# Optimization experiments

Hardware: AMD Instinct MI355X
Metric: run time of the kernel (lower is better)

Reference implementation:

```python
"""Hybrid bidirectional encoder trunk (4 layers) applied to two request batches with shared weights.

Even layers: one combined input projection feeds two parallel head groups, a bidirectional S5
diagonal complex state-space mixer (32 groups of 16 channels, 64 complex states per group) and a
bidirectional RWKV-7 time mixer (8 heads of 64). Each branch is multiplied by its own SiLU gate
path, the branches are concatenated and sent through one output projection.
Odd layers: windowed (+-128) grouped-query attention with per-head sink logit, ALiBi distance
penalty and QK RMS-norm, evaluated in banded 128-query blocks, with a SiLU gate path.
Every layer: x <- x + mixer(RMSNorm(x)).

Inputs:  x_prompt (BATCH, SEQ, D_MODEL), x_sample (DEC_BATCH, DEC_SEQ, D_MODEL), weights.
Outputs: (y_prompt (BATCH, SEQ, D_MODEL), y_sample (DEC_BATCH, DEC_SEQ, D_MODEL)).
"""
import math
import jax, jax.numpy as jnp
from jax import lax

D_MODEL = 1024
BATCH = 4
SEQ = 8192
DEPTH = 4
DEC_BATCH = 1
DEC_SEQ = 16384

N_EVEN = (DEPTH + 1) // 2
N_ODD = DEPTH // 2
EPS = 1e-6
F32 = jnp.float32

S5_WIDTH = D_MODEL // 2
S5_GROUP = 16
S5_GROUPS = S5_WIDTH // S5_GROUP
S5_STATE = 64
DT_MIN = 1e-3
DT_MAX = 1e-1

RW_WIDTH = D_MODEL // 2
RW_HEAD = 64
RW_HEADS = RW_WIDTH // RW_HEAD
RW_LORA_W = 64
RW_LORA_A = 64
RW_LN_EPS = 64e-5
RW_SHIFTED = 3 * RW_WIDTH + RW_LORA_W + RW_LORA_A

EVEN_IN = 2 * S5_WIDTH + RW_SHIFTED + RW_WIDTH
EVEN_MIX = S5_WIDTH + RW_WIDTH

AT_HEADS = 16
AT_KV_HEADS = 4
AT_GROUP = AT_HEADS // AT_KV_HEADS
AT_HEAD_DIM = D_MODEL // AT_HEADS
AT_WINDOW = 128
AT_BLOCK = 128
AT_WIDTH = AT_HEADS * AT_HEAD_DIM
AT_KV_WIDTH = AT_KV_HEADS * AT_HEAD_DIM
ODD_IN = 2 * AT_WIDTH + 2 * AT_KV_WIDTH
NEG_INF = -1e30


def rms_norm(x, g):
    xf = x.astype(F32)
    y = xf * lax.rsqrt(jnp.mean(xf * xf, axis=-1, keepdims=True) + EPS)
    return (y * g.astype(F32)).astype(x.dtype)


def _complex_affine_op(c1, c2):
    a1r, a1i, b1r, b1i = c1
    a2r, a2i, b2r, b2i = c2
    return (a2r * a1r - a2i * a1i,
            a2r * a1i + a2i * a1r,
            a2r * b1r - a2i * b1i + b2r,
            a2r * b1i + a2i * b1r + b2i)


def s5_direction(u, a_re, a_im, log_dt, b_re, b_im, c_re, c_im, reverse):
    dt = jnp.exp(log_dt.astype(F32))[:, None]
    ar = a_re.astype(F32)
    ai = a_im.astype(F32)
    mag = jnp.exp(ar * dt)
    lr = mag * jnp.cos(ai * dt)
    li = mag * jnp.sin(ai * dt)
    den = ar * ar + ai * ai
    nr = lr - 1.0
    qr = (nr * ar + li * ai) / den
    qi = (li * ar - nr * ai) / den
    br = b_re.astype(F32)
    bi = b_im.astype(F32)
    bbr = qr[..., None] * br - qi[..., None] * bi
    bbi = qr[..., None] * bi + qi[..., None] * br
    hr = jnp.einsum('blgc,gnc->blgn', u, bbr)
    hi = jnp.einsum('blgc,gnc->blgn', u, bbi)
    shp = hr.shape
    _, _, hr, hi = lax.associative_scan(
        _complex_affine_op,
        (jnp.broadcast_to(lr, shp), jnp.broadcast_to(li, shp), hr, hi),
        reverse=reverse, axis=1)
    return (jnp.einsum('blgn,gcn->blgc', hr, c_re.astype(F32))
            - jnp.einsum('blgn,gcn->blgc', hi, c_im.astype(F32)))


def s5_branch(u, z, p):
    B, L, _ = u.shape
    uf = u.astype(F32)
    ug = uf.reshape(B, L, S5_GROUPS, S5_GROUP)
    y = (s5_direction(ug, p['s5_a_re'][0], p['s5_a_im'][0], p['s5_log_dt'][0],
                      p['s5_b_re'][0], p['s5_b_im'][0], p['s5_c_re'][0], p['s5_c_im'][0], False)
         + s5_direction(ug, p['s5_a_re'][1], p['s5_a_im'][1], p['s5_log_dt'][1],
                        p['s5_b_re'][1], p['s5_b_im'][1], p['s5_c_re'][1], p['s5_c_im'][1], True))
    y = y.reshape(B, L, S5_WIDTH) + p['s5_d'].astype(F32) * uf
    y = jax.nn.gelu(y)
    y = y * jax.nn.sigmoid(y @ p['s5_glu_w'].astype(F32) + p['s5_glu_b'].astype(F32))
    return y * jax.nn.silu(z.astype(F32))


def centred_shift(x, mu):
    xp = jnp.pad(x, ((0, 0), (1, 1), (0, 0)))
    nb = 0.5 * (xp[:, :-2] + xp[:, 2:])
    return x + mu * (nb - x)


def rwkv_scan(r, w, k, v, kk, b, reverse):
    Bsz, H, N = r.shape[1:]

    def step(S, inp):
        r_t, w_t, k_t, v_t, kk_t, b_t = inp
        sa = -jnp.einsum('bhvk,bhk->bhv', S, kk_t)
        S = (S * w_t[:, :, None, :] + sa[..., None] * b_t[:, :, None, :]
             + v_t[..., None] * k_t[:, :, None, :])
        return S, jnp.einsum('bhvk,bhk->bhv', S, r_t)

    S0 = jnp.zeros((Bsz, H, N, N), F32)
    _, y = lax.scan(step, S0, (r, w, k, v, kk, b), reverse=reverse)
    return y


def rwkv_branch(h, z, p):
    B, L, _ = h.shape
    h = centred_shift(h.astype(F32), p['rw_mu'].astype(F32))
    r, k, v, lw, la = jnp.split(h, [RW_WIDTH, 2 * RW_WIDTH, 3 * RW_WIDTH,
                                    3 * RW_WIDTH + RW_LORA_W], axis=-1)
    a = jax.nn.sigmoid(p['rw_a0'].astype(F32) + la @ p['rw_a_up'].astype(F32))
    tw = jnp.tanh(lw)

    def decay(d):
        wl = -jax.nn.softplus(-(p['rw_w0'][d].astype(F32) + tw @ p['rw_w_up'][d].astype(F32))) - 0.5
        return jnp.exp(-jnp.exp(wl))

    heads = lambda t: t.reshape(B, L, RW_HEADS, RW_HEAD)
    kk = heads(k * p['rw_k_k'].astype(F32))
    kk = kk / jnp.maximum(jnp.sqrt(jnp.sum(kk * kk, axis=-1, keepdims=True)), 1e-12)
    k = k * (1.0 + (a - 1.0) * p['rw_k_a'].astype(F32))
    rh, kh, vh, ah = heads(r), heads(k), heads(v), heads(a)
    tm = lambda t: jnp.swapaxes(t, 0, 1)
    R, K, V, KK, BB = tm(rh), tm(kh), tm(vh), tm(kk), tm(kk * ah)
    y = (rwkv_scan(R, tm(heads(decay(0))), K, V, KK, BB, False)
         + rwkv_scan(R, tm(heads(decay(1))), K, V, KK, BB, True))
    y = tm(y)
    mean = jnp.mean(y, axis=-1, keepdims=True)
    var = jnp.mean(jnp.square(y - mean), axis=-1, keepdims=True)
    y = ((y - mean) * lax.rsqrt(var + RW_LN_EPS)).reshape(B, L, RW_WIDTH)
    y = y * p['rw_ln_g'].astype(F32) + p['rw_ln_b'].astype(F32)
    bonus = jnp.sum(rh * kh * p['rw_r_k'].astype(F32), axis=-1, keepdims=True) * vh
    y = y + bonus.reshape(B, L, RW_WIDTH)
    return y * jax.nn.silu(z.astype(F32))


def alibi_slopes():
    return jnp.exp2(-8.0 * jnp.arange(1, AT_HEADS + 1, dtype=F32) / AT_HEADS)


def rms_head(t, g):
    tf = t.astype(F32)
    return tf * lax.rsqrt(jnp.mean(tf * tf, axis=-1, keepdims=True) + EPS) * g.astype(F32)


def attn_branch(h, p):
    B, L, _ = h.shape
    q, k, v, z = jnp.split(h, [AT_WIDTH, AT_WIDTH + AT_KV_WIDTH,
                               AT_WIDTH + 2 * AT_KV_WIDTH], axis=-1)
    q = rms_head(q.reshape(B, L, AT_HEADS, AT_HEAD_DIM), p['at_q_norm']) * (AT_HEAD_DIM ** -0.5)
    k = rms_head(k.reshape(B, L, AT_KV_HEADS, AT_HEAD_DIM), p['at_k_norm'])
    v = v.reshape(B, L, AT_KV_HEADS, AT_HEAD_DIM).astype(F32)
    nb = L // AT_BLOCK
    qb = q.reshape(B, nb, AT_BLOCK, AT_KV_HEADS, AT_GROUP, AT_HEAD_DIM).transpose(1, 0, 2, 3, 4, 5)

    def band(t):
        tp = jnp.pad(t, ((0, 0), (AT_BLOCK, AT_BLOCK), (0, 0), (0, 0)))
        tp = tp.reshape(B, nb + 2, AT_BLOCK, AT_KV_HEADS, AT_HEAD_DIM)
        w = jnp.concatenate([tp[:, :-2], tp[:, 1:-1], tp[:, 2:]], axis=2)
        return jnp.swapaxes(w, 0, 1)

    kb, vb = band(k), band(v)
    rel = AT_BLOCK + jnp.arange(AT_BLOCK)[:, None] - jnp.arange(3 * AT_BLOCK)[None, :]
    in_win = jnp.abs(rel) <= AT_WINDOW
    slopes = alibi_slopes().reshape(AT_KV_HEADS, AT_GROUP)
    bias = -slopes[:, :, None, None] * jnp.abs(rel).astype(F32)
    sink = p['at_sink'].astype(F32).reshape(1, AT_KV_HEADS, AT_GROUP, 1)

    def block(args):
        i, qi, ki, vi = args
        s_pos = (i - 1) * AT_BLOCK + jnp.arange(3 * AT_BLOCK)
        valid = in_win & ((s_pos >= 0) & (s_pos < L))[None, :]
        s = jnp.einsum('bqkgd,bskd->bkgqs', qi, ki) + bias
        s = jnp.where(valid, s, NEG_INF)
        m = jnp.maximum(jnp.max(s, axis=-1), sink)
        pr = jnp.exp(s - m[..., None])
        den = jnp.sum(pr, axis=-1) + jnp.exp(sink - m)
        o = jnp.einsum('bkgqs,bskd->bqkgd', pr, vi)
        return o / jnp.transpose(den, (0, 3, 1, 2))[..., None]

    o = lax.map(block, (jnp.arange(nb), qb, kb, vb))
    o = o.transpose(1, 0, 2, 3, 4, 5).reshape(B, L, AT_WIDTH)
    return o * jax.nn.silu(z.astype(F32))


def even_layer(x, p):
    h = rms_norm(x, p['norm'])
    proj = h @ p['w_in']
    u, z_s5, h_rw, z_rw = jnp.split(
        proj, [S5_WIDTH, 2 * S5_WIDTH, 2 * S5_WIDTH + RW_SHIFTED], axis=-1)
    ya = s5_branch(u, z_s5, p)
    yb = rwkv_branch(h_rw, z_rw, p)
    y = jnp.concatenate([ya, yb], axis=-1).astype(x.dtype) @ p['w_out']
    return x + y.astype(x.dtype)


def odd_layer(x, p):
    h = rms_norm(x, p['norm'])
    o = attn_branch(h @ p['w_in'], p)
    return x + (o.astype(x.dtype) @ p['w_out']).astype(x.dtype)


def setup_inputs(seed: int = 0) -> dict:
    key = jax.random.key(seed)
    ks = iter(jax.random.split(key, 40))
    nrm = lambda shape, scale: scale * jax.random.normal(next(ks), shape, F32)
    NE, NO, G, N = N_EVEN, N_ODD, S5_GROUPS, S5_STATE
    a_im_base = jnp.pi * jnp.arange(N, dtype=F32)
    return {
        'x_prompt': nrm((BATCH, SEQ, D_MODEL), 1.0),
        'x_sample': nrm((DEC_BATCH, DEC_SEQ, D_MODEL), 1.0),
        'ev_norm': 1.0 + nrm((NE, D_MODEL), 0.02),
        'ev_w_in': nrm((NE, D_MODEL, EVEN_IN), D_MODEL ** -0.5),
        's5_a_re': -0.5 + nrm((NE, 2, G, N), 0.01),
        's5_a_im': a_im_base + nrm((NE, 2, G, N), 0.01),
        's5_log_dt': jax.random.uniform(next(ks), (NE, 2, G), F32,
                                        math.log(DT_MIN), math.log(DT_MAX)),
        's5_b_re': nrm((NE, 2, G, N, S5_GROUP), (2 * S5_GROUP) ** -0.5),
        's5_b_im': nrm((NE, 2, G, N, S5_GROUP), (2 * S5_GROUP) ** -0.5),
        's5_c_re': nrm((NE, 2, G, S5_GROUP, N), (2 * N) ** -0.5),
        's5_c_im': nrm((NE, 2, G, S5_GROUP, N), (2 * N) ** -0.5),
        's5_d': nrm((NE, S5_WIDTH), 1.0),
        's5_glu_w': nrm((NE, S5_WIDTH, S5_WIDTH), S5_WIDTH ** -0.5),
        's5_glu_b': nrm((NE, S5_WIDTH), 0.01),
        'rw_mu': jax.random.uniform(next(ks), (NE, RW_SHIFTED), F32),
        'rw_w0': jax.random.uniform(next(ks), (NE, 2, RW_WIDTH), F32, -6.0, -1.0),
        'rw_w_up': nrm((NE, 2, RW_LORA_W, RW_WIDTH), 0.05),
        'rw_a0': nrm((NE, RW_WIDTH), 0.1),
        'rw_a_up': nrm((NE, RW_LORA_A, RW_WIDTH), 0.05),
        'rw_k_k': 0.85 + nrm((NE, RW_WIDTH), 0.02),
        'rw_k_a': 1.0 + nrm((NE, RW_WIDTH), 0.02),
        'rw_r_k': nrm((NE, RW_HEADS, RW_HEAD), 0.1),
        'rw_ln_g': 1.0 + nrm((NE, RW_WIDTH), 0.02),
        'rw_ln_b': nrm((NE, RW_WIDTH), 0.01),
        'ev_w_out': nrm((NE, EVEN_MIX, D_MODEL), EVEN_MIX ** -0.5),
        'od_norm': 1.0 + nrm((NO, D_MODEL), 0.02),
        'od_w_in': nrm((NO, D_MODEL, ODD_IN), D_MODEL ** -0.5),
        'at_q_norm': 1.0 + nrm((NO, AT_HEAD_DIM), 0.02),
        'at_k_norm': 1.0 + nrm((NO, AT_HEAD_DIM), 0.02),
        'at_sink': nrm((NO, AT_HEADS), 1.0),
        'od_w_out': nrm((NO, AT_WIDTH, D_MODEL), AT_WIDTH ** -0.5),
    }


def reference(x_prompt, x_sample, ev_norm, ev_w_in, s5_a_re, s5_a_im, s5_log_dt,
              s5_b_re, s5_b_im, s5_c_re, s5_c_im, s5_d, s5_glu_w, s5_glu_b,
              rw_mu, rw_w0, rw_w_up, rw_a0, rw_a_up, rw_k_k, rw_k_a, rw_r_k,
              rw_ln_g, rw_ln_b, ev_w_out, od_norm, od_w_in, at_q_norm, at_k_norm,
              at_sink, od_w_out):
    ev = {'norm': ev_norm, 'w_in': ev_w_in, 's5_a_re': s5_a_re, 's5_a_im': s5_a_im,
          's5_log_dt': s5_log_dt, 's5_b_re': s5_b_re, 's5_b_im': s5_b_im,
          's5_c_re': s5_c_re, 's5_c_im': s5_c_im, 's5_d': s5_d, 's5_glu_w': s5_glu_w,
          's5_glu_b': s5_glu_b, 'rw_mu': rw_mu, 'rw_w0': rw_w0, 'rw_w_up': rw_w_up,
          'rw_a0': rw_a0, 'rw_a_up': rw_a_up, 'rw_k_k': rw_k_k, 'rw_k_a': rw_k_a,
          'rw_r_k': rw_r_k, 'rw_ln_g': rw_ln_g, 'rw_ln_b': rw_ln_b, 'w_out': ev_w_out}
    od = {'norm': od_norm, 'w_in': od_w_in, 'at_q_norm': at_q_norm,
          'at_k_norm': at_k_norm, 'at_sink': at_sink, 'w_out': od_w_out}

    def trunk(x):
        for layer in range(DEPTH):
            j = layer // 2
            if layer % 2 == 0:
                x = even_layer(x, {n: a[j] for n, a in ev.items()})
            else:
                x = odd_layer(x, {n: a[j] for n, a in od.items()})
        return x

    y_prompt = trunk(x_prompt)
    y_sample = trunk(x_sample)
    return (y_prompt, y_sample)
```

## Files before the change

kernel.hip:

```cpp
#include <hip/hip_runtime.h>
#include <cstdio>
#include <cstdint>

#define GAS __attribute__((address_space(1)))
#define LAS __attribute__((address_space(3)))
typedef unsigned short bf16_t;
typedef short bf16x8 __attribute__((ext_vector_type(8)));
typedef float f32x4 __attribute__((ext_vector_type(4)));
typedef float f32x2 __attribute__((ext_vector_type(2)));
typedef float f32x16 __attribute__((ext_vector_type(16)));
typedef unsigned u32x4 __attribute__((ext_vector_type(4)));
typedef unsigned u32x2 __attribute__((ext_vector_type(2)));
typedef __bf16 bf16x2_t __attribute__((ext_vector_type(2)));
typedef GAS unsigned gu32;
typedef short v4i16_t __attribute__((ext_vector_type(4)));

constexpr int T = 49152;
constexpr int TP = 32768;
constexpr int DM = 1024;
constexpr int NINST = T / 16;
constexpr int EV_N = 3328;
constexpr int PRW_LD = 2304;
constexpr int OD_N = 2560;

constexpr size_t MiB = 1u << 20;
constexpr size_t WS_CTL = 0, CTL_ZERO_BYTES = 1 * MiB;
constexpr size_t WS_WIN = 1 * MiB;
constexpr size_t WS_WOUT = 8 * MiB;
constexpr size_t WS_WGLU = 10 * MiB;
constexpr size_t WS_BMAT = 11 * MiB;
constexpr size_t WS_W2 = 15 * MiB;
constexpr size_t WS_A = 24 * MiB;
constexpr size_t WS_UH = 120 * MiB;
constexpr size_t WS_ZS5 = 216 * MiB;
constexpr size_t WS_PRW = 264 * MiB;
constexpr size_t WS_LORA = 23 * MiB;
constexpr size_t WS_RWH = 480 * MiB;
constexpr size_t WS_END = 504 * MiB;

constexpr int CW_BAR = 4096;

__device__ __forceinline__ unsigned f2bf(float f) { unsigned u = __builtin_bit_cast(unsigned, f); return (u + 0x7fffu + ((u >> 16) & 1u)) >> 16; }
__device__ __forceinline__ unsigned pk2(float lo, float hi) { f32x2 v = {lo, hi}; bf16x2_t b = __builtin_convertvector(v, bf16x2_t); return __builtin_bit_cast(unsigned, b); }
__device__ __forceinline__ float bf2f(unsigned short u) { return __builtin_bit_cast(float, (unsigned)u << 16); }
__device__ __forceinline__ float bflo(unsigned u) { return __builtin_bit_cast(float, u << 16); }
__device__ __forceinline__ float bfhi(unsigned u) { return __builtin_bit_cast(float, u & 0xffff0000u); }
__device__ __forceinline__ float sigmoidf_(float v) { return __builtin_amdgcn_rcpf(1.0f + __expf(-v)); }
__device__ __forceinline__ float siluf_(float v) { return v * sigmoidf_(v); }
__device__ __forceinline__ float gelu_tanh(float x) { const float u = 0.7978845608028654f * (x + 0.044715f * x * x * x); return x * sigmoidf_(2.0f * u); }
template <int CTRL> __device__ __forceinline__ float dpp_f(float x) { return __builtin_bit_cast(float, __builtin_amdgcn_update_dpp(0, __builtin_bit_cast(int, x), CTRL, 0xf, 0xf, true)); }
__device__ __forceinline__ float wave_sum_fast(float x) {
    x += dpp_f<0xB1>(x); x += dpp_f<0x4E>(x); x += dpp_f<0x141>(x); x += dpp_f<0x140>(x);
    return (__builtin_bit_cast(float, __builtin_amdgcn_readlane(__builtin_bit_cast(int, x), 0)) + __builtin_bit_cast(float, __builtin_amdgcn_readlane(__builtin_bit_cast(int, x), 16)))
         + (__builtin_bit_cast(float, __builtin_amdgcn_readlane(__builtin_bit_cast(int, x), 32)) + __builtin_bit_cast(float, __builtin_amdgcn_readlane(__builtin_bit_cast(int, x), 48)));
}
__device__ __forceinline__ float reduce8(float x) { x += dpp_f<0xB1>(x); x += dpp_f<0x4E>(x); x += dpp_f<0x141>(x); return x; }
__device__ __forceinline__ void unpack8(const u32x4 w, float (&f)[8]) {
    f[0] = bflo(w.x); f[1] = bfhi(w.x); f[2] = bflo(w.y); f[3] = bfhi(w.y); f[4] = bflo(w.z); f[5] = bfhi(w.z); f[6] = bflo(w.w); f[7] = bfhi(w.w);
}
__device__ __forceinline__ u32x4 pack8(const float (&f)[8]) { u32x4 w; w.x = pk2(f[0], f[1]); w.y = pk2(f[2], f[3]); w.z = pk2(f[4], f[5]); w.w = pk2(f[6], f[7]); return w; }

namespace pg8 {
constexpr int BM = 256, BK = 64, HALF = 128, HTB = HALF * BK * 2, STAGE_BYTES = 8 * HTB, NXCD = 8, WGM = 8;
__host__ __device__ __forceinline__ int lds_byte(int r, int c) { const int st = (r >> 4) * 2 + (c >> 5), rr = r & 15, cc = c & 31, ob = rr * 64 + cc * 2; return st * 1024 + (ob ^ (((ob >> 9) & 1) << 5)); }
__host__ __device__ __forceinline__ void stage_rc(int b, int& R, int& C) { const int st = b / 1024, sb = b % 1024, swz = sb ^ (((sb >> 9) & 1) << 5); R = (st >> 1) * 16 + swz / 64; C = (st & 1) * 32 + (swz % 64) / 2; }
__host__ __device__ __forceinline__ int perm32(int rho) { const int n = rho >> 4, i = rho & 15; return 8 * (i >> 2) + 4 * n + (i & 3); }

struct Unit { int pm, pn, pb; };
struct Gemm { const bf16_t* A; const bf16_t* Bt; int K, lda, ldb; };

struct StaticOrder {
    int nM, nN, nwg, G, c;
    __device__ void init(int M, int N, int G_, int c_) { nM = M / BM; nN = N / BM; nwg = nM * nN; G = G_; c = c_; }
    __device__ bool next(int i, Unit& u) const {
        const long L = (long)i * G + c; if (L >= nwg) return false;
        int wgid = (int)L; { const int q = nwg / NXCD, r = nwg % NXCD, xcd = wgid % NXCD, off = wgid / NXCD; wgid = (xcd < r ? xcd * (q + 1) : r * (q + 1) + (xcd - r) * q) + off; }
        const int nig = WGM * nN, gid = wgid / nig, fm = gid * WGM, gsz = (nM - fm) < WGM ? (nM - fm) : WGM;
        u.pm = fm + ((wgid % nig) % gsz); u.pn = (wgid % nig) / gsz; u.pb = u.pn; return true;
    }
};
struct SpanOrder : StaticOrder {
    int base, stride, cnt;
    __device__ bool next(int i, Unit& u) const { if (i >= cnt) return false; StaticOrder t = *this; t.G = 1; t.c = base + i * stride; return t.StaticOrder::next(0, u); }
};
struct GroupedOrder {
    int nM, per, G, c;
    __device__ void init(int nM_, int per_, int G_, int c_) { nM = nM_; per = per_; G = G_; c = c_; }
    __device__ bool next(int i, Unit& u) const { const int L = i * G + c; if (L >= nM) return false; u.pm = L; u.pn = 0; u.pb = L / per; return true; }
};

template <class T> __device__ __forceinline__ void acc_zero(T& acc) {
#pragma unroll
    for (int a = 0; a < 2; ++a)
#pragma unroll
        for (int b = 0; b < 2; ++b)
#pragma unroll
            for (int m = 0; m < 4; ++m)
#pragma unroll
                for (int n = 0; n < 2; ++n) acc[a][b][m][n] = (f32x4){0.f, 0.f, 0.f, 0.f}; }
struct EpiBf16 {
    static constexpr bool PERM = true;
    bf16_t* O; int ldc;
    __device__ __forceinline__ void init(f32x4 (&acc)[2][2][4][2], const Unit&, int, int, int, int) const { acc_zero(acc); }
    __device__ __forceinline__ void operator()(const f32x4 (&acc)[2][2][4][2], const Unit& u, int wr, int wc, int fr, int fq) const {
        const int row0 = u.pm * BM + wr * 64 + fr, col0 = u.pn * BM + wc * 32 + 8 * fq;
#pragma unroll
        for (int ai = 0; ai < 2; ++ai)
#pragma unroll
            for (int m = 0; m < 4; ++m) { bf16_t* rowp = O + (size_t)(row0 + ai * HALF + m * 16) * ldc + col0;
#pragma unroll
                for (int bj = 0; bj < 2; ++bj) { const f32x4 v0 = acc[ai][bj][m][0], v1 = acc[ai][bj][m][1];
                    u32x4 w; w.x = pk2(v0[0], v0[1]); w.y = pk2(v0[2], v0[3]); w.z = pk2(v1[0], v1[1]); w.w = pk2(v1[2], v1[3]);
                    *(u32x4*)(rowp + bj * HALF) = w; } }
    }
};
struct EpiEvenIn {
    static constexpr bool PERM = true;
    bf16_t* UH; bf16_t* ZS5; bf16_t* PRW;
    __device__ __forceinline__ void init(f32x4 (&acc)[2][2][4][2], const Unit&, int, int, int, int) const { acc_zero(acc); }
    __device__ __forceinline__ void operator()(const f32x4 (&acc)[2][2][4][2], const Unit& u, int wr, int wc, int fr, int fq) const {
        const int row0 = u.pm * BM + wr * 64 + fr, col0 = u.pn * BM + wc * 32 + 8 * fq;
#pragma unroll
        for (int ai = 0; ai < 2; ++ai)
#pragma unroll
            for (int m = 0; m < 4; ++m) { const int row = row0 + ai * HALF + m * 16;
#pragma unroll
                for (int bj = 0; bj < 2; ++bj) { const f32x4 v0 = acc[ai][bj][m][0], v1 = acc[ai][bj][m][1]; const int col = col0 + bj * HALF;
                    u32x4 w; w.x = pk2(v0[0], v0[1]); w.y = pk2(v0[2], v0[3]); w.z = pk2(v1[0], v1[1]); w.w = pk2(v1[2], v1[3]);
                    bf16_t* p;
                    if (u.pn < 2) p = UH + ((size_t)((col >> 4) * NINST + (row >> 4)) * 512 + (row & 15) * 16 + (col & 15));
                    else if (u.pn < 4) p = ZS5 + (size_t)row * 512 + (col - 512);
                    else p = PRW + (size_t)row * PRW_LD + (col - 1024);
                    *(u32x4*)p = w; } }
    }
};
struct EpiS5Out {
    static constexpr bool PERM = true;
    bf16_t* YG;
    __device__ __forceinline__ void init(f32x4 (&acc)[2][2][4][2], const Unit&, int, int, int, int) const { acc_zero(acc); }
    __device__ __forceinline__ void operator()(const f32x4 (&acc)[2][2][4][2], const Unit& u, int wr, int wc, int fr, int fq) const {
        const int row0 = u.pm * BM + wr * 64 + fr, col0 = wc * 32 + 8 * fq;
#pragma unroll
        for (int ai = 0; ai < 2; ++ai)
#pragma unroll
            for (int m = 0; m < 4; ++m) { const int row = row0 + ai * HALF + m * 16; const int g = row / NINST, inst = row - g * NINST;
#pragma unroll
                for (int bj = 0; bj < 2; ++bj) { const f32x4 v0 = acc[ai][bj][m][0], v1 = acc[ai][bj][m][1]; const int col = col0 + bj * HALF;
                    u32x4 w; w.x = pk2(gelu_tanh(v0[0]), gelu_tanh(v0[1])); w.y = pk2(gelu_tanh(v0[2]), gelu_tanh(v0[3])); w.z = pk2(gelu_tanh(v1[0]), gelu_tanh(v1[1])); w.w = pk2(gelu_tanh(v1[2]), gelu_tanh(v1[3]));
                    *(u32x4*)(YG + (size_t)(inst * 16 + (col >> 4)) * 512 + g * 16 + (col & 15)) = w; } }
    }
};
struct EpiGlu {
    static constexpr bool PERM = true;
    const bf16_t* YG; const bf16_t* ZS5; const float* bias; bf16_t* MIX;
    __device__ __forceinline__ void init(f32x4 (&acc)[2][2][4][2], const Unit&, int, int, int, int) const { acc_zero(acc); }
    __device__ __forceinline__ void operator()(const f32x4 (&acc)[2][2][4][2], const Unit& u, int wr, int wc, int fr, int fq) const {
        const int row0 = u.pm * BM + wr * 64 + fr, col0 = u.pn * BM + wc * 32 + 8 * fq;
#pragma unroll
        for (int bj = 0; bj < 2; ++bj) { const int col = col0 + bj * HALF;
            const f32x4 b0 = *(const f32x4*)(bias + col), b1 = *(const f32x4*)(bias + col + 4);
#pragma unroll
            for (int ai = 0; ai < 2; ++ai)
#pragma unroll
                for (int m = 0; m < 4; ++m) { const int row = row0 + ai * HALF + m * 16;
                    const f32x4 v0 = acc[ai][bj][m][0] + b0, v1 = acc[ai][bj][m][1] + b1;
                    float yg[8], z[8], o[8]; unpack8(*(const u32x4*)(YG + (size_t)row * 512 + col), yg); unpack8(*(const u32x4*)(ZS5 + (size_t)row * 512 + col), z);
#pragma unroll
                    for (int i = 0; i < 4; ++i) { o[i] = yg[i] * sigmoidf_(v0[i]) * siluf_(z[i]); o[4 + i] = yg[4 + i] * sigmoidf_(v1[i]) * siluf_(z[4 + i]); }
                    *(u32x4*)(MIX + (size_t)row * 1024 + col) = pack8(o); } }
    }
};
struct EpiRes {
    static constexpr bool PERM = false;
    const float* b0; const float* b1; float* out;
    __device__ __forceinline__ void init(f32x4 (&acc)[2][2][4][2], const Unit& u, int wr, int wc, int fr, int fq) const {
        const int row0 = u.pm * BM + wr * 64 + fr, col0 = u.pn * BM + wc * 32 + 4 * fq;
#pragma unroll
        for (int ai = 0; ai < 2; ++ai)
#pragma unroll
            for (int m = 0; m < 4; ++m) { const int row = row0 + ai * HALF + m * 16; const float* bp = (row < TP ? b0 + (size_t)row * DM : b1 + (size_t)(row - TP) * DM) + col0;
#pragma unroll
                for (int bj = 0; bj < 2; ++bj)
#pragma unroll
                    for (int n = 0; n < 2; ++n) acc[ai][bj][m][n] = *(const f32x4*)(bp + bj * HALF + n * 16); }
    }
    __device__ __forceinline__ void operator()(const f32x4 (&acc)[2][2][4][2], const Unit& u, int wr, int wc, int fr, int fq) const {
        const int row0 = u.pm * BM + wr * 64 + fr, col0 = u.pn * BM + wc * 32 + 4 * fq;
#pragma unroll
        for (int ai = 0; ai < 2; ++ai)
#pragma unroll
            for (int m = 0; m < 4; ++m) { const int row = row0 + ai * HALF + m * 16; float* op = out + (size_t)row * DM + col0;
#pragma unroll
                for (int bj = 0; bj < 2; ++bj)
#pragma unroll
                    for (int n = 0; n < 2; ++n) *(f32x4*)(op + bj * HALF + n * 16) = acc[ai][bj][m][n]; }
    }
};

template <class Epi, class Sched>
__device__ __forceinline__ void gemm_phase(LAS unsigned char* lds, const Gemm g, const Sched& S, const Epi& E, const int tid) {
    const int wid = __builtin_amdgcn_readfirstlane(tid >> 6), lane = tid & 63, wr = wid >> 2, wc = wid & 3, fr = lane & 15, fq = lane >> 4;
    const int K = g.K, nt = K / BK;
    unsigned voffA[2], voffB[2];
#pragma unroll
    for (int i = 0; i < 2; ++i) { int R, C; stage_rc(tid * 16 + i * 8192, R, C); const int Rb = Epi::PERM ? ((R & ~31) + perm32(R & 31)) : R;
        voffA[i] = (unsigned)(R * g.lda + C) * 2u; voffB[i] = (unsigned)(Rb * g.ldb + C) * 2u; }
    const size_t kstep = (size_t)(BK * 2);
    const size_t hstepA = (size_t)HALF * g.lda * 2, hstepB = (size_t)HALF * g.ldb * 2;
    const size_t tstepA = 2 * hstepA, tstepB = 2 * hstepB;
    const unsigned ldsw = (unsigned)wid * 1024u;
    const int aoff = lds_byte(wr * 64 + fr, fq * 8), boff = lds_byte(wc * 32 + fr, fq * 8);
#define PG8_SA(b, h) (((b) * 2 + (h)) * HTB)
#define PG8_SB(b, h) ((4 + (b) * 2 + (h)) * HTB)
#define PG8_STAGE(bufoff, gbase, voff) do { _Pragma("unroll") for (int _i = 0; _i < 2; ++_i) \
        __builtin_amdgcn_global_load_lds((const unsigned*)((const char*)(gbase) + (voff)[_i]), (LAS unsigned*)(lds + (bufoff) + ldsw + _i * 8192), 16, 0, 0); } while (0)
#define PG8_LDA(dst, b, h) do { _Pragma("unroll") for (int m = 0; m < 4; ++m) _Pragma("unroll") for (int k = 0; k < 2; ++k) dst[m][k] = *(const LAS bf16x8*)(lds + PG8_SA(b, h) + aoff + m * 2048 + k * 1024); } while (0)
#define PG8_LDB(dst, b, h) do { _Pragma("unroll") for (int n = 0; n < 2; ++n) _Pragma("unroll") for (int k = 0; k < 2; ++k) dst[n][k] = *(const LAS bf16x8*)(lds + PG8_SB(b, h) + boff + n * 2048 + k * 1024); } while (0)
#define PG8_MMA(ai, bj, At, Bt) do { __builtin_amdgcn_s_setprio(1); _Pragma("unroll") for (int m = 0; m < 4; ++m) _Pragma("unroll") for (int n = 0; n < 2; ++n) _Pragma("unroll") for (int k = 0; k < 2; ++k) \
        acc[ai][bj][m][n] = __builtin_amdgcn_mfma_f32_16x16x32_bf16(Bt[n][k], At[m][k], acc[ai][bj][m][n], 0, 0, 0); __builtin_amdgcn_s_setprio(0); } while (0)
#define PG8_WAIT_V(n) asm volatile("s_waitcnt vmcnt(" #n ")" ::: "memory")
#define PG8_WAIT_L(n) asm volatile("s_waitcnt lgkmcnt(" #n ")" ::: "memory")
#define PG8_BAR __builtin_amdgcn_s_barrier()
#define PG8_SCHED __builtin_amdgcn_sched_barrier(0)
    Unit cur, nxt; int ui = 0;
    if (!S.next(0, cur)) return;
    f32x4 acc[2][2][4][2];
    E.init(acc, cur, wr, wc, fr, fq);
    bf16x8 At[4][2], B0[2][2], B1[2][2];
    const char* cA = (const char*)g.A + (size_t)cur.pm * tstepA; const char* cB = (const char*)g.Bt + (size_t)cur.pb * tstepB;
    PG8_STAGE(PG8_SB(0, 0), cB, voffB); PG8_STAGE(PG8_SB(0, 1), cB + hstepB, voffB); PG8_STAGE(PG8_SA(0, 0), cA, voffA); PG8_STAGE(PG8_SA(0, 1), cA + hstepA, voffA);
    if (wr == 1) PG8_BAR;
    PG8_WAIT_V(2); PG8_BAR;
    PG8_STAGE(PG8_SB(1, 0), cB + kstep, voffB); PG8_STAGE(PG8_SA(1, 0), cA + kstep, voffA); PG8_STAGE(PG8_SB(1, 1), cB + hstepB + kstep, voffB);
    PG8_WAIT_V(0); PG8_BAR;
    for (;;) {
        const bool has_next = S.next(ui + 1, nxt);
        const char* nA = has_next ? (const char*)g.A + (size_t)nxt.pm * tstepA : cA; const char* nB = has_next ? (const char*)g.Bt + (size_t)nxt.pb * tstepB : cB;
#pragma unroll 1
        for (int t = 0; t < nt; t += 2) {
            const bool last = (t == nt - 2);
            const char* a1 = cA + (size_t)(t + 1) * kstep;
            const char* a2 = last ? nA : cA + (size_t)(t + 2) * kstep; const char* b2 = last ? nB : cB + (size_t)(t + 2) * kstep;
            const char* a3 = a2 + kstep; const char* b3 = b2 + kstep;
            PG8_LDB(B0, 0, 0); PG8_LDB(B1, 0, 1); PG8_SCHED; PG8_LDA(At, 0, 0); PG8_STAGE(PG8_SA(1, 1), a1 + hstepA, voffA);
            if (t) PG8_WAIT_V(8); PG8_WAIT_L(0); PG8_BAR; PG8_MMA(0, 0, At, B0); PG8_MMA(0, 1, At, B1); PG8_BAR; PG8_SCHED;
            PG8_LDA(At, 0, 1); PG8_STAGE(PG8_SB(0, 0), b2, voffB); PG8_STAGE(PG8_SB(0, 1), b2 + hstepB, voffB); PG8_STAGE(PG8_SA(0, 0), a2, voffA);
            if (t) PG8_WAIT_V(8); PG8_WAIT_L(0); PG8_BAR; PG8_MMA(1, 0, At, B0); PG8_MMA(1, 1, At, B1); PG8_BAR; PG8_SCHED;
            PG8_LDB(B0, 1, 0); PG8_LDB(B1, 1, 1); PG8_SCHED; PG8_LDA(At, 1, 0); PG8_STAGE(PG8_SA(0, 1), a2 + hstepA, voffA);
            PG8_WAIT_V(8); PG8_WAIT_L(0); PG8_BAR; PG8_MMA(0, 0, At, B0); PG8_MMA(0, 1, At, B1); PG8_BAR; PG8_SCHED;
            PG8_LDA(At, 1, 1); PG8_STAGE(PG8_SB(1, 0), b3, voffB); PG8_STAGE(PG8_SB(1, 1), b3 + hstepB, voffB); PG8_STAGE(PG8_SA(1, 0), a3, voffA);
            PG8_WAIT_V(8); PG8_WAIT_L(0); PG8_BAR; PG8_MMA(1, 0, At, B0); PG8_MMA(1, 1, At, B1); PG8_BAR; PG8_SCHED;
        }
        PG8_WAIT_V(0);
        if (wr == 0) PG8_BAR;
        E(acc, cur, wr, wc, fr, fq);
        if (!has_next) break;
        E.init(acc, nxt, wr, wc, fr, fq);
        cur = nxt; cA = nA; cB = nB; ++ui;
        if (wr == 1) PG8_BAR;
    }
    PG8_WAIT_V(0);
    PG8_BAR;
#undef PG8_SA
#undef PG8_SB
#undef PG8_STAGE
#undef PG8_LDA
#undef PG8_LDB
#undef PG8_MMA
#undef PG8_WAIT_V
#undef PG8_WAIT_L
#undef PG8_BAR
#undef PG8_SCHED
}
}

__device__ __forceinline__ int lane_id() { int l; asm volatile("v_mbcnt_lo_u32_b32 %0, -1, 0\n\tv_mbcnt_hi_u32_b32 %0, -1, %0" : "=v"(l)); return l; }
#define RLX_AGENT __ATOMIC_RELAXED, __HIP_MEMORY_SCOPE_AGENT
#define XB_TMO      128
#define XB_XCNT(j)  (256  + 64 * (j))
#define XB_XSUB(j)  (1280 + 64 * (j))
#define XB_XGEN(j)  (2304 + 64 * (j))
#define XB_TOP      3328
#define XB_TOPGEN   3392
#define XCD_BAR_WORDS 3456
#define XB_SPIN_CAP (1u << 22)
__device__ __forceinline__ unsigned xb_ld(unsigned* p)              { return __hip_atomic_load(p, __ATOMIC_RELAXED, __HIP_MEMORY_SCOPE_AGENT); }
__device__ __forceinline__ unsigned xb_add(unsigned* p, unsigned v) { return __hip_atomic_fetch_add(p, v, __ATOMIC_RELAXED, __HIP_MEMORY_SCOPE_AGENT); }
__device__ __forceinline__ unsigned xb_xcc_id() { return (unsigned)__builtin_amdgcn_s_getreg((3 << 11) | 20) & 0xFu; }
#define XB_SPIN(cond, bar) do { unsigned _sp = 0; while (cond) { __builtin_amdgcn_s_sleep(1); \
    if ((++_sp & 255u) == 0u) { if (xb_ld(&(bar)[XB_TMO])) break; if (_sp > XB_SPIN_CAP) { atomicAdd(&(bar)[XB_TMO], 1u); break; } } } } while (0)
struct XcdBarrier { unsigned* bar; unsigned x; volatile LAS unsigned* st; };
__device__ __forceinline__ XcdBarrier xcd_barrier_post(unsigned* bar, volatile LAS unsigned* st, bool leader) {
    XcdBarrier b; b.bar = bar; b.x = xb_xcc_id(); b.st = st;
    if (leader) (void)xb_add(&bar[XB_XCNT(b.x)], 1u);
    return b;
}
__device__ __forceinline__ void xcd_barrier_complete(unsigned* bar, unsigned x, unsigned& nloc, unsigned& nx) {
    const unsigned G = gridDim.x * gridDim.y * gridDim.z;
    unsigned sum, cnt, mine, sp = 0u;
    for (;;) {
        sum = 0u; cnt = 0u; mine = 0u;
#pragma unroll
        for (unsigned j = 0; j < 16; ++j) { const unsigned c = xb_ld(&bar[XB_XCNT(j)]); sum += c; cnt += (c > 0u) ? 1u : 0u; mine = (j == x) ? c : mine; }
        if (sum == G) break;
        __builtin_amdgcn_s_sleep(1);
        if ((++sp & 255u) == 0u) { if (xb_ld(&bar[XB_TMO])) break; if (sp > XB_SPIN_CAP) { atomicAdd(&bar[XB_TMO], 1u); break; } }
    }
    nloc = mine > 0u ? mine : 1u; nx = cnt > 0u ? cnt : 1u;
}
__device__ __forceinline__ void xcd_barrier(const XcdBarrier& b, int wave_s) {
    asm volatile("s_waitcnt vmcnt(0)" ::: "memory");
    __syncthreads();
    if (wave_s == 0 && lane_id() == 0) {
        unsigned* bar = b.bar;
        __builtin_amdgcn_s_waitcnt(0);
        unsigned nloc = b.st[0], nx = b.st[1];
        if (nloc == 0u) { xcd_barrier_complete(bar, b.x, nloc, nx); b.st[0] = nloc; b.st[1] = nx; }
        const unsigned old = xb_add(&bar[XB_XSUB(b.x)], 1u);
        const unsigned gen = old / nloc;
        if (old + 1u == (gen + 1u) * nloc) {
            __builtin_amdgcn_fence(__ATOMIC_RELEASE, "agent");
            asm volatile("s_waitcnt vmcnt(0)" ::: "memory");
            const unsigned og = xb_add(&bar[XB_TOP], 1u);
            const unsigned tg = og / nx;
            if (og + 1u == (tg + 1u) * nx) xb_add(&bar[XB_TOPGEN], 1u);
            else XB_SPIN(xb_ld(&bar[XB_TOPGEN]) == tg, bar);
            __builtin_amdgcn_fence(__ATOMIC_ACQUIRE, "agent");
            xb_add(&bar[XB_XGEN(b.x)], 1u);
            asm volatile("s_waitcnt vmcnt(0)" ::: "memory");
        } else {
            XB_SPIN(xb_ld(&bar[XB_XGEN(b.x)]) == gen, bar);
            __builtin_amdgcn_fence(__ATOMIC_ACQUIRE, "agent");
            asm volatile("s_waitcnt vmcnt(0)" ::: "memory");
        }
    }
    __syncthreads();
}

constexpr int NWAVES = 8;
constexpr int RING_BYTES = 131072;
constexpr int LDSCTL_OFF = RING_BYTES, MISC_OFF = LDSCTL_OFF + 320;
constexpr int LDS_BYTES = 147456;
struct Args { const float* in[31]; float* out; unsigned char* ws; int ph_lo, ph_hi; };
typedef const __attribute__((address_space(4))) Args* KArgs;
__device__ __forceinline__ KArgs opaque(KArgs p) { unsigned long long v = (unsigned long long)p; asm volatile("" : "+s"(v)); return (KArgs)v; }
enum { I_XP = 0, I_XS, I_EVNORM, I_EVWIN, I_S5ARE, I_S5AIM, I_S5LOGDT, I_S5BRE, I_S5BIM, I_S5CRE, I_S5CIM, I_S5D, I_S5GLUW, I_S5GLUB, I_RWMU, I_RWW0, I_RWWUP, I_RWA0, I_RWAUP,
       I_RWKK, I_RWKA, I_RWRK, I_RWLNG, I_RWLNB, I_EVWOUT, I_ODNORM, I_ODWIN, I_ATQN, I_ATKN, I_ATSINK, I_ODWOUT };

__device__ __forceinline__ void transpose_item(const float* W, int K, int N, bf16_t* WT, LAS float* scr, int item, int lane) {
    const int nblk = N / 32, kb = item / nblk, nb = item % nblk, k0 = 64 * kb, n0 = 32 * nb;
#pragma unroll 8
    for (int i = 0; i < 32; ++i) { const int kk = 2 * i + (lane >> 5); scr[kk * 33 + (lane & 31)] = W[(size_t)(k0 + kk) * N + n0 + (lane & 31)]; }
    asm volatile("s_waitcnt lgkmcnt(0)" ::: "memory");
    const int c = lane & 7;
#pragma unroll
    for (int j = 0; j < 4; ++j) { const int n = (lane >> 3) + 8 * j; const LAS float* s = scr + (8 * c) * 33 + n;
        u32x4 o; o.x = pk2(s[0 * 33], s[1 * 33]); o.y = pk2(s[2 * 33], s[3 * 33]); o.z = pk2(s[4 * 33], s[5 * 33]); o.w = pk2(s[6 * 33], s[7 * 33]);
        *(GAS u32x4*)(WT + (size_t)(n0 + n) * K + k0 + 8 * c) = o; }
    asm volatile("s_waitcnt lgkmcnt(0)" ::: "memory");
}

__device__ __forceinline__ void rms_rows2_to_bf16(const float* xrow0, const float* xrow1, const float* gain, bf16_t* orow0, bf16_t* orow1, int lane) {
    const GAS f32x4* xr0 = (const GAS f32x4*)xrow0 + lane; const GAS f32x4* xr1 = (const GAS f32x4*)xrow1 + lane; const GAS f32x4* gr = (const GAS f32x4*)gain + lane;
    f32x4 v0[4], v1[4]; float s0 = 0.f, s1 = 0.f;
#pragma unroll
    for (int j = 0; j < 4; ++j) { v0[j] = xr0[64 * j]; v1[j] = xr1[64 * j]; }
#pragma unroll
    for (int j = 0; j < 4; ++j) { s0 += (v0[j].x * v0[j].x + v0[j].y * v0[j].y) + (v0[j].z * v0[j].z + v0[j].w * v0[j].w); s1 += (v1[j].x * v1[j].x + v1[j].y * v1[j].y) + (v1[j].z * v1[j].z + v1[j].w * v1[j].w); }
    const float r0 = 1.0f / sqrtf(wave_sum_fast(s0) * (1.f / DM) + 1e-6f), r1 = 1.0f / sqrtf(wave_sum_fast(s1) * (1.f / DM) + 1e-6f);
    GAS u32x2* o0 = (GAS u32x2*)orow0 + lane; GAS u32x2* o1 = (GAS u32x2*)orow1 + lane;
#pragma unroll
    for (int j = 0; j < 4; ++j) { const f32x4 gg = gr[64 * j]; u32x2 w;
        w.x = pk2(v0[j].x * r0 * gg.x, v0[j].y * r0 * gg.y); w.y = pk2(v0[j].z * r0 * gg.z, v0[j].w * r0 * gg.w); o0[64 * j] = w;
        w.x = pk2(v1[j].x * r1 * gg.x, v1[j].y * r1 * gg.y); w.y = pk2(v1[j].z * r1 * gg.z, v1[j].w * r1 * gg.w); o1[64 * j] = w; }
}

__device__ __forceinline__ void s5_prep_group(KArgs a, int j, int g, int part, LAS unsigned char* lds, bf16_t* Bmat, bf16_t* W2, const int tid) {
    LAS f32x2* pw = (LAS f32x2*)lds;
    LAS f32x2* bb = pw + 2 * 17 * 64;
    LAS f32x2* cc = bb + 2 * 64 * 16;
    LAS float* Kl = (LAS float*)(cc + 2 * 16 * 64);
    LAS float* Dg = Kl + 2 * 16 * 256;
    const float* a_re = a->in[I_S5ARE]; const float* a_im = a->in[I_S5AIM]; const float* log_dt = a->in[I_S5LOGDT];
    const float* b_re = a->in[I_S5BRE]; const float* b_im = a->in[I_S5BIM]; const float* c_re = a->in[I_S5CRE]; const float* c_im = a->in[I_S5CIM];
    for (int e = tid; e < 2 * 17 * 64; e += 512) { const int d = e / (17 * 64), tau = (e / 64) % 17, n = e & 63; const int gi = ((j * 2 + d) * 32 + g);
        const float dt = __expf(log_dt[gi]), ar = a_re[gi * 64 + n], ai = a_im[gi * 64 + n];
        const float mag = __expf(ar * dt * (float)tau); float sn, cs; __sincosf(ai * dt * (float)tau, &sn, &cs); pw[e] = (f32x2){mag * cs, mag * sn}; }
    for (int e = tid; e < 2 * 64 * 16; e += 512) { const int d = e / 1024, n = (e >> 4) & 63, c = e & 15; const int gi = ((j * 2 + d) * 32 + g);
        const float dt = __expf(log_dt[gi]), ar = a_re[gi * 64 + n], ai = a_im[gi * 64 + n];
        const float mag = __expf(ar * dt); float sn, cs; __sincosf(ai * dt, &sn, &cs); const float lr = mag * cs, li = mag * sn;
        const float den = ar * ar + ai * ai, nr = lr - 1.0f, qr = (nr * ar + li * ai) / den, qi = (li * ar - nr * ai) / den;
        const float br = b_re[((size_t)gi * 64 + n) * 16 + c], bi = b_im[((size_t)gi * 64 + n) * 16 + c];
        bb[e] = (f32x2){qr * br - qi * bi, qr * bi + qi * br}; }
    for (int e = tid; e < 2 * 16 * 64; e += 512) { const int d = e / 1024, c = (e >> 6) & 15, n = e & 63; const int gi = ((j * 2 + d) * 32 + g);
        cc[e] = (f32x2){c_re[((size_t)gi * 16 + c) * 64 + n], c_im[((size_t)gi * 16 + c) * 64 + n]}; }
    if (tid < 16) Dg[tid] = a->in[I_S5D][j * 512 + g * 16 + tid];
    __syncthreads();
    { const int d = tid >> 8, tau = (tid >> 4) & 15, c = tid & 15; float acc[16];
#pragma unroll
        for (int i = 0; i < 16; ++i) acc[i] = 0.f;
        for (int n = 0; n < 64; ++n) { const f32x2 C = cc[(d * 16 + c) * 64 + n], P = pw[(d * 17 + tau) * 64 + n]; const float mr = C.x * P.x - C.y * P.y, mi = C.x * P.y + C.y * P.x;
#pragma unroll
            for (int i = 0; i < 16; ++i) { const f32x2 B = bb[(d * 64 + n) * 16 + i]; acc[i] += mr * B.x - mi * B.y; } }
#pragma unroll
        for (int i = 0; i < 16; ++i) Kl[((d * 16 + tau) * 16 + c) * 16 + i] = acc[i]; }
    __syncthreads();
    bf16_t* W2g = W2 + (size_t)g * 256 * 512; bf16_t* Bg = Bmat + (size_t)g * 256 * 256;
    for (int e = part * 64 * 64 + tid; e < (part + 1) * 64 * 64; e += 512) { const int row = e >> 6, ch = e & 63, t = row >> 4, c = row & 15; float v[8];
        if (ch < 32) { const int s = ch >> 1, c0 = (ch & 1) * 8;
#pragma unroll
            for (int i = 0; i < 8; ++i) { const int cp = c0 + i; float x = 0.f;
                if (s <= t) x += Kl[((0 * 16 + (t - s)) * 16 + c) * 16 + cp];
                if (s >= t) x += Kl[((1 * 16 + (s - t)) * 16 + c) * 16 + cp];
                if (s == t && cp == c) x += Dg[c];
                v[i] = x; }
        } else { const int idx = (ch - 32) * 8, d = idx >> 7, ri = (idx >> 6) & 1, n0 = idx & 63; const int tau = d == 0 ? t + 1 : 16 - t;
#pragma unroll
            for (int i = 0; i < 8; ++i) { const f32x2 C = cc[(d * 16 + c) * 64 + n0 + i], P = pw[(d * 17 + tau) * 64 + n0 + i];
                v[i] = ri == 0 ? (C.x * P.x - C.y * P.y) : -(C.x * P.y + C.y * P.x); }
        }
        *(GAS u32x4*)(W2g + (size_t)row * 512 + ch * 8) = pack8(v); }
    for (int e = part * 64 * 32 + tid; e < (part + 1) * 64 * 32; e += 512) { const int row = e >> 5, ch = e & 31, d = row >> 7, ri = (row >> 6) & 1, n = row & 63, s = ch >> 1, c0 = (ch & 1) * 8; float v[8];
        const f32x2 P = pw[(d * 17 + (d == 0 ? 15 - s : s)) * 64 + n];
#pragma unroll
        for (int i = 0; i < 8; ++i) { const f32x2 B = bb[(d * 64 + n) * 16 + c0 + i]; v[i] = ri == 0 ? (P.x * B.x - P.y * B.y) : (P.x * B.y + P.y * B.x); }
        *(GAS u32x4*)(Bg + (size_t)row * 256 + ch * 8) = pack8(v); }
    __syncthreads();
}

template <bool PASSB>
__device__ __forceinline__ void s5_carry_seg(KArgs a, int j, int unit, const bf16_t* Hend, float* SEGE, bf16_t* UH, int lane) {
    const int segidx = unit >> 6, gd = unit & 63, g = gd >> 1, d = gd & 1;
    const int seq = segidx < 64 ? segidx >> 4 : 4, seg = segidx < 64 ? segidx & 15 : segidx - 64, segbase = segidx - seg;
    const int inst0 = seq < 4 ? seq * 512 : 2048, cnt = seq < 4 ? 512 : 1024;
    const int gi = (j * 2 + d) * 32 + g;
    const float dt = expf(a->in[I_S5LOGDT][gi]), ar = a->in[I_S5ARE][gi * 64 + lane], ai = a->in[I_S5AIM][gi * 64 + lane];
    const float mag = expf(ar * dt * 16.f); float sn, cs; sincosf(ai * dt * 16.f, &sn, &cs); const float lr = mag * cs, li = mag * sn;
    float hr = 0.f, hi = 0.f;
    if (PASSB) { float sr = lr, si = li;
#pragma unroll
        for (int q = 0; q < 5; ++q) { const float nr = sr * sr - si * si, ni = 2.f * sr * si; sr = nr; si = ni; }
        for (int s0 = 0; s0 < seg; s0 += 8) { float er[8], ei[8];
#pragma unroll
            for (int k = 0; k < 8; ++k) { const bool v = s0 + k < seg; const float* p = SEGE + ((size_t)(segbase + (v ? s0 + k : 0)) * 64 + gd) * 128 + lane; er[k] = v ? p[0] : 0.f; ei[k] = v ? p[64] : 0.f; }
#pragma unroll
            for (int k = 0; k < 8; ++k) if (s0 + k < seg) { const float nr = sr * hr - si * hi + er[k], ni = sr * hi + si * hr + ei[k]; hr = nr; hi = ni; } } }
    const GAS bf16_t* hp = (const GAS bf16_t*)Hend + (size_t)g * NINST * 256 + d * 128 + lane;
    GAS bf16_t* up = (GAS bf16_t*)UH + (size_t)g * NINST * 512 + 256 + d * 128 + lane;
    for (int i0 = 0; i0 < 32; i0 += 8) {
        float er[8], ei[8];
#pragma unroll
        for (int k = 0; k < 8; ++k) { const int q = 32 * seg + i0 + k; const int inst = inst0 + (d == 0 ? q : cnt - 1 - q); er[k] = bf2f(hp[(size_t)inst * 256]); ei[k] = bf2f(hp[(size_t)inst * 256 + 64]); }
#pragma unroll
        for (int k = 0; k < 8; ++k) { const int q = 32 * seg + i0 + k; const int inst = inst0 + (d == 0 ? q : cnt - 1 - q);
            if (PASSB) { up[(size_t)inst * 512] = (bf16_t)f2bf(hr); up[(size_t)inst * 512 + 64] = (bf16_t)f2bf(hi); }
            const float nr = lr * hr - li * hi + er[k], ni = lr * hi + li * hr + ei[k]; hr = nr; hi = ni; }
    }
    if (!PASSB) { float* p = SEGE + ((size_t)segidx * 64 + gd) * 128 + lane; p[0] = hr; p[64] = hi; }
}

constexpr int SH_SEG = 128, SH_NSEG = T / SH_SEG;
__device__ __forceinline__ bool seq_first_row(int t) { return t < TP ? (t & 8191) == 0 : t == TP; }
__device__ __forceinline__ bool seq_end_row(int t) { return t < TP ? (t & 8191) == 0 : (t == TP || t == T); }
__device__ __forceinline__ void shift_save_halo(const bf16_t* PRW, bf16_t* HALO, int task, int lane) {
    const int seg = task >> 1, which = task & 1, t0 = seg * SH_SEG;
    const int src = which == 0 ? t0 - 1 : t0 + SH_SEG; const bool valid = which == 0 ? !seq_first_row(t0) : !seq_end_row(t0 + SH_SEG);
    for (int ch = lane; ch < 208; ch += 64) { u32x4 v = {0u, 0u, 0u, 0u}; if (valid) v = *(const GAS u32x4*)(PRW + (size_t)src * PRW_LD + 8 * ch); *(GAS u32x4*)(HALO + ((size_t)task * 1664) + 8 * ch) = v; }
}
__device__ __forceinline__ float tanh_fast_(float x) { return 1.0f - 2.0f * __builtin_amdgcn_rcpf(__expf(2.0f * x) + 1.0f); }
__device__ __forceinline__ void shift_rows(KArgs a, int j, bf16_t* PRW, const bf16_t* HALO, int task, int lane) {
    const int seg = task >> 2, cg = task & 3, ch = cg * 64 + lane, t0 = seg * SH_SEG;
    if (ch >= 208) return;
    const bool is_lw = ch >= 192 && ch < 200;
    float mu[8]; { const f32x4 m0 = *(const GAS f32x4*)(a->in[I_RWMU] + j * 1664 + 8 * ch), m1 = *(const GAS f32x4*)(a->in[I_RWMU] + j * 1664 + 8 * ch + 4);
#pragma unroll
        for (int i = 0; i < 4; ++i) { mu[i] = m0[i]; mu[4 + i] = m1[i]; } }
    GAS bf16_t* base = (GAS bf16_t*)PRW + (size_t)t0 * PRW_LD + 8 * ch;
    float prev[8], cur[8];
    unpack8(*(const GAS u32x4*)(HALO + ((size_t)(2 * seg) * 1664) + 8 * ch), prev); unpack8(*(const GAS u32x4*)base, cur);
    float kkv[8];
#pragma unroll
    for (int i = 0; i < 8; ++i) kkv[i] = 0.f;
    if (cg == 1) { const f32x4 k0 = *(const GAS f32x4*)(a->in[I_RWKK] + j * 512 + 8 * lane), k1 = *(const GAS f32x4*)(a->in[I_RWKK] + j * 512 + 8 * lane + 4);
#pragma unroll
        for (int i = 0; i < 4; ++i) { kkv[i] = k0[i]; kkv[4 + i] = k1[i]; } }
    for (int r0 = 0; r0 < SH_SEG; r0 += 4) { u32x4 nx[4];
#pragma unroll
        for (int u = 0; u < 4; ++u) { const int r = r0 + u + 1; nx[u] = r < SH_SEG ? *(const GAS u32x4*)(base + (size_t)r * PRW_LD) : *(const GAS u32x4*)(HALO + ((size_t)(2 * seg + 1) * 1664) + 8 * ch); }
#pragma unroll
        for (int u = 0; u < 4; ++u) { float nxt[8], o[8]; unpack8(nx[u], nxt); float ss = 0.f;
#pragma unroll
            for (int i = 0; i < 8; ++i) { const float v = cur[i] + mu[i] * (0.5f * (prev[i] + nxt[i]) - cur[i]); o[i] = is_lw ? tanh_fast_(v) : v; prev[i] = cur[i]; cur[i] = nxt[i]; const float t = v * kkv[i]; ss += t * t; }
            *(GAS u32x4*)(base + (size_t)(r0 + u) * PRW_LD) = pack8(o);
            if (cg == 1) { ss = reduce8(ss); if ((lane & 7) == 0) *(GAS float*)((GAS bf16_t*)PRW + (size_t)(t0 + r0 + u) * PRW_LD + 2176 + 2 * (lane >> 3)) = 1.0f / fmaxf(sqrtf(ss), 1e-12f); } } }
}

namespace rw {
constexpr int SC = 512, NSC = T / SC, NUNIT = NSC * 16;
constexpr int WK_BYTES = 65536, IMG_BYTES = 16384;
constexpr int RS = 144;
constexpr int O_W = 0, O_QG = 2304, O_BGT = 4608, O_KGT = 6656, O_VT = 8704, O_AQB = 10752, O_AQK = 11264, O_UT = 11776, O_GC = 15872;
constexpr int TMP_OFF = 32768, TMP_BYTES = 14336;
constexpr int T_LA = 0, T_TW = 2304, T_AG = 4608, T_AGT = 6912, T_BGI = 8960, T_KGI = 11264, T_AAB = 0, T_AAK = 1024, T_TINV = 1536;
#define MFMA16(a, b, c) __builtin_amdgcn_mfma_f32_16x16x32_bf16((a), (b), (c), 0, 0, 0)
__device__ __forceinline__ bf16x8 mk8(u32x2 lo, u32x2 hi) { const u32x4 v = {lo.x, lo.y, hi.x, hi.y}; return __builtin_bit_cast(bf16x8, v); }
__device__ __forceinline__ bf16x8 zero8() { const u32x4 v = {0u, 0u, 0u, 0u}; return __builtin_bit_cast(bf16x8, v); }
__device__ __forceinline__ void wave_lds_fence() { asm volatile("s_waitcnt lgkmcnt(0)" ::: "memory"); __builtin_amdgcn_wave_barrier(); asm volatile("" ::: "memory"); }

template <bool P3>
__device__ __forceinline__ void s1_issue(const bf16_t* PRW, int h, int d, int e, long sc_row0, int p0, int lane, u32x4 (&rl)[2][2], u32x2 (&rk4)[4], u32x2 (&rr)[2], u32x2 (&rv)[2]) {
    const int lr = lane & 15, kq = lane >> 4;
    const int tsc = d ? (SC - 1) - (p0 + lr) : (p0 + lr); const GAS bf16_t* rp = (const GAS bf16_t*)PRW + (sc_row0 + tsc) * PRW_LD;
#pragma unroll
    for (int ks = 0; ks < 2; ++ks) { rl[0][ks] = *(const GAS u32x4*)(rp + 1536 + 32 * ks + 8 * kq); rl[1][ks] = *(const GAS u32x4*)(rp + 1600 + 32 * ks + 8 * kq); }
#pragma unroll
    for (int cl = 0; cl < 2; ++cl) rk4[cl] = *(const GAS u32x2*)(rp + 512 + 64 * h + 16 * (2 * e + cl) + 4 * kq);
    rk4[2].x = *(const GAS unsigned*)(rp + 2176 + 2 * h); rk4[2].y = 0u; rk4[3] = (u32x2){0u, 0u};
#pragma unroll
    for (int cl = 0; cl < 2; ++cl) { rr[cl] = (u32x2){0u, 0u}; rv[cl] = *(const GAS u32x2*)(rp + 1024 + 64 * h + 16 * (2 * e + cl) + 4 * kq); }
}
constexpr int CST_OFF = 61440;
constexpr int BSP_OFF = 64256;

template <bool P3, int VAR = 0>
__device__ __forceinline__ void stage1(int h, int d, int s, int e, long sc_row0, int p0, bool nxt, LAS unsigned char* wl, const bf16_t* PRW, const bf16_t* aupT, const bf16x8 (&lwAp)[2][2], const bf16x8 (&lwW)[2][2], bf16_t* BON,
                                       int lane, u32x4 (&rl)[2][2], u32x2 (&rk4)[4], u32x2 (&rr)[2], u32x2 (&rv)[2]) {
    LAS unsigned char* img = wl + s * IMG_BYTES; LAS unsigned char* tmp = wl + TMP_OFF + s * TMP_BYTES; const LAS float* cst = (const LAS float*)(wl + CST_OFF);
    LAS float* bsp = (LAS float*)(wl + BSP_OFF) + s * 32;
    const int lr = lane & 15, kq = lane >> 4;
    const int tsc = d ? (SC - 1) - (p0 + lr) : (p0 + lr); const long row = sc_row0 + tsc;
    float kx[8], rx[8], vx[8]; float inv;
    bf16x8 lwA[2][2];
#pragma unroll
    for (int cl = 0; cl < 2; ++cl)
#pragma unroll
        for (int ks = 0; ks < 2; ++ks) lwA[cl][ks] = lwAp[cl][ks];
    if (P3) {
#pragma unroll
        for (int cl = 0; cl < 2; ++cl) rr[cl] = *(const GAS u32x2*)((const GAS bf16_t*)PRW + row * PRW_LD + 64 * h + 16 * (2 * e + cl) + 4 * kq); }
    { inv = __builtin_bit_cast(float, rk4[2].x);
#pragma unroll
        for (int cl = 0; cl < 2; ++cl) { const int c0 = 16 * (2 * e + cl) + 4 * kq; const u32x2 wk = rk4[cl], wr = rr[cl], wv = rv[cl];
            kx[4 * cl] = bflo(wk.x); kx[4 * cl + 1] = bfhi(wk.x); kx[4 * cl + 2] = bflo(wk.y); kx[4 * cl + 3] = bfhi(wk.y);
            rx[4 * cl] = bflo(wr.x); rx[4 * cl + 1] = bfhi(wr.x); rx[4 * cl + 2] = bflo(wr.y); rx[4 * cl + 3] = bfhi(wr.y);
            vx[4 * cl] = bflo(wv.x); vx[4 * cl + 1] = bfhi(wv.x); vx[4 * cl + 2] = bflo(wv.y); vx[4 * cl + 3] = bfhi(wv.y);
            *(LAS bf16_t*)(img + O_VT + ((c0 + 0) * 16 + lr) * 2) = (bf16_t)(wv.x & 0xffffu); *(LAS bf16_t*)(img + O_VT + ((c0 + 1) * 16 + lr) * 2) = (bf16_t)(wv.x >> 16);
            *(LAS bf16_t*)(img + O_VT + ((c0 + 2) * 16 + lr) * 2) = (bf16_t)(wv.y & 0xffffu); *(LAS bf16_t*)(img + O_VT + ((c0 + 3) * 16 + lr) * 2) = (bf16_t)(wv.y >> 16); } }
    f32x4 accA[2], accW[2];
#pragma unroll
    for (int cl = 0; cl < 2; ++cl) { accA[cl] = (f32x4){0.f, 0.f, 0.f, 0.f}; accW[cl] = (f32x4){0.f, 0.f, 0.f, 0.f}; }
    if (!(VAR & 8))
#pragma unroll
    for (int ks = 0; ks < 2; ++ks) { const bf16x8 btw = __builtin_bit_cast(bf16x8, rl[0][ks]), bla = __builtin_bit_cast(bf16x8, rl[1][ks]);
#pragma unroll
        for (int cl = 0; cl < 2; ++cl) { accA[cl] = MFMA16(lwA[cl][ks], bla, accA[cl]); accW[cl] = MFMA16(lwW[cl][ks], btw, accW[cl]); } }
    float av[8], G[8];
#pragma unroll
    for (int cl = 0; cl < 2; ++cl) { const int c0 = 16 * (2 * e + cl) + 4 * kq;
        const f32x4 a0 = *(const LAS f32x4*)(cst + 5 * 64 + c0), w0 = *(const LAS f32x4*)(cst + 6 * 64 + c0);
#pragma unroll
        for (int r = 0; r < 4; ++r) { const int ix = 4 * cl + r; av[ix] = sigmoidf_(a0[r] + accA[cl][r]);
            const float lw = -0.6065306597126334f * sigmoidf_(w0[r] + accW[cl][r]);
            float x = lw; x += dpp_f<0x111>(x); x += dpp_f<0x112>(x); x += dpp_f<0x114>(x); x += dpp_f<0x118>(x); G[ix] = x; } }
    if (lr == 15) {
#pragma unroll
        for (int cl = 0; cl < 2; ++cl) *(LAS f32x4*)(img + O_GC + (16 * (2 * e + cl) + 4 * kq) * 4) = (f32x4){__expf(G[4 * cl]), __expf(G[4 * cl + 1]), __expf(G[4 * cl + 2]), __expf(G[4 * cl + 3])}; }
    float bs = 0.f;
#pragma unroll
    for (int cl = 0; cl < 2; ++cl) { float ag[4], bgi[4], kgi[4], qg[4]; const int c0 = 16 * (2 * e + cl) + 4 * kq;
        const f32x4 kk = *(const LAS f32x4*)(cst + 7 * 64 + c0), ka = *(const LAS f32x4*)(cst + 8 * 64 + c0), rk = *(const LAS f32x4*)(cst + 9 * 64 + c0);
#pragma unroll
        for (int r = 0; r < 4; ++r) { const int ix = 4 * cl + r; const float kap = kx[ix] * kk[r] * inv, b = kap * av[ix], k2 = kx[ix] * (1.0f + (av[ix] - 1.0f) * ka[r]);
            const float eg = __expf(G[ix]); const float egx = __builtin_bit_cast(float, __builtin_amdgcn_update_dpp(0x3f800000, __builtin_bit_cast(int, eg), 0x111, 0xf, 0xf, false));
            const float einv = __builtin_amdgcn_rcpf(eg);
            ag[r] = -kap * egx; bgi[r] = b * einv; kgi[r] = k2 * einv; qg[r] = rx[ix] * eg;
            if (P3) bs += rx[ix] * k2 * rk[r]; }
        u32x2 w;
        w.x = pk2(ag[0], ag[1]); w.y = pk2(ag[2], ag[3]); *(LAS u32x2*)(tmp + T_AG + lr * RS + c0 * 2) = w;
        w.x = pk2(bgi[0], bgi[1]); w.y = pk2(bgi[2], bgi[3]); *(LAS u32x2*)(tmp + T_BGI + lr * RS + c0 * 2) = w;
        w.x = pk2(kgi[0], kgi[1]); w.y = pk2(kgi[2], kgi[3]); *(LAS u32x2*)(tmp + T_KGI + lr * RS + c0 * 2) = w;
        if (P3) { w.x = pk2(qg[0], qg[1]); w.y = pk2(qg[2], qg[3]); *(LAS u32x2*)(img + O_QG + lr * RS + c0 * 2) = w; }
#pragma unroll
        for (int r = 0; r < 4; ++r) { *(LAS bf16_t*)(tmp + T_AGT + ((c0 + r) * 16 + lr) * 2) = (bf16_t)f2bf(ag[r]);
            *(LAS bf16_t*)(img + O_BGT + ((c0 + r) * 16 + lr) * 2) = (bf16_t)f2bf(bgi[r]); *(LAS bf16_t*)(img + O_KGT + ((c0 + r) * 16 + lr) * 2) = (bf16_t)f2bf(kgi[r]); }
        asm volatile("" ::: "memory"); }
    if (P3) { bs += __shfl_xor(bs, 16); bs += __shfl_xor(bs, 32); if (kq == 0) bsp[e * 16 + lr] = bs; }
    __syncthreads();
    if (P3 && d == 0) { const float bt = bsp[lr] + bsp[16 + lr];
#pragma unroll
        for (int cl = 0; cl < 2; ++cl) { const int c0 = 16 * (2 * e + cl) + 4 * kq; u32x2 w; w.x = pk2(bt * vx[4 * cl], bt * vx[4 * cl + 1]); w.y = pk2(bt * vx[4 * cl + 2], bt * vx[4 * cl + 3]); *(GAS u32x2*)(BON + row * 512 + 64 * h + c0) = w; } }
    if (e == 0) {
        f32x4 dab = {0.f, 0.f, 0.f, 0.f}, dak = dab;
#pragma unroll
        for (int ks = 0; ks < 2; ++ks) { const int o = lr * RS + (32 * ks + 8 * kq) * 2;
            const bf16x8 fa = *(const LAS bf16x8*)(tmp + T_AG + o), fb = *(const LAS bf16x8*)(tmp + T_BGI + o), fk = *(const LAS bf16x8*)(tmp + T_KGI + o);
            dab = MFMA16(fa, fb, dab);
            dak = MFMA16(fk, fa, dak); }
        f32x4 lt; u32x2 w; float m[4];
#pragma unroll
        for (int r = 0; r < 4; ++r) lt[r] = (lr < 4 * kq + r) ? dab[r] : 0.f;
        *(LAS f32x4*)(tmp + T_AAB + (lr * 16 + 4 * kq) * 4) = lt;
#pragma unroll
        for (int r = 0; r < 4; ++r) m[r] = (4 * kq + r < lr) ? dak[r] : 0.f;
        w.x = pk2(m[0], m[1]); w.y = pk2(m[2], m[3]); *(LAS u32x2*)(tmp + T_AAK + (lr * 16 + 4 * kq) * 2) = w;
        wave_lds_fence();
        float x[16];
#pragma unroll
        for (int c2 = 7; c2 >= 0; --c2) { f32x4 l4[2][4];
#pragma unroll
            for (int cc = 0; cc < 2; ++cc)
#pragma unroll
                for (int q4 = 0; q4 < 4; ++q4) l4[cc][q4] = *(const LAS f32x4*)(tmp + T_AAB + ((2 * c2 + cc) * 16 + 4 * q4) * 4);
#pragma unroll
            for (int cc = 1; cc >= 0; --cc) { const int cidx = 2 * c2 + cc; float sacc = (lr == cidx) ? 1.f : 0.f;
#pragma unroll
                for (int i = 1; i < 16; ++i) if (i > cidx) sacc += x[i] * l4[cc][i >> 2][i & 3];
                x[cidx] = sacc; }
            asm volatile("" ::: "memory"); }
        if (kq == 0) { float lo8[8], hi8[8];
#pragma unroll
            for (int i = 0; i < 8; ++i) { lo8[i] = x[i]; hi8[i] = x[8 + i]; }
            *(LAS u32x4*)(tmp + T_TINV + lr * 32) = pack8(lo8); *(LAS u32x4*)(tmp + T_TINV + lr * 32 + 16) = pack8(hi8); }
    } else if (P3) {
        f32x4 dqb = {0.f, 0.f, 0.f, 0.f}, dqk = dqb;
#pragma unroll
        for (int ks = 0; ks < 2; ++ks) { const int o = lr * RS + (32 * ks + 8 * kq) * 2;
            const bf16x8 fb = *(const LAS bf16x8*)(tmp + T_BGI + o), fk = *(const LAS bf16x8*)(tmp + T_KGI + o), fq = *(const LAS bf16x8*)(img + O_QG + o);
            dqb = MFMA16(fb, fq, dqb);
            dqk = MFMA16(fk, fq, dqk); }
        u32x2 w; float m[4];
#pragma unroll
        for (int r = 0; r < 4; ++r) m[r] = (4 * kq + r <= lr) ? dqb[r] : 0.f;
        w.x = pk2(m[0], m[1]); w.y = pk2(m[2], m[3]); *(LAS u32x2*)(img + O_AQB + (lr * 16 + 4 * kq) * 2) = w;
#pragma unroll
        for (int r = 0; r < 4; ++r) m[r] = (4 * kq + r <= lr) ? dqk[r] : 0.f;
        w.x = pk2(m[0], m[1]); w.y = pk2(m[2], m[3]); *(LAS u32x2*)(img + O_AQK + (lr * 16 + 4 * kq) * 2) = w;
    }
    asm volatile("" ::: "memory");
    if (nxt && !(VAR & 4)) s1_issue<P3>(PRW, h, d, e, sc_row0, p0 + 32, lane, rl, rk4, rr, rv);
    __syncthreads();
    { const bf16x8 tB = kq < 2 ? *(const LAS bf16x8*)(tmp + T_TINV + (lr * 16 + 8 * kq) * 2) : zero8();
        const bf16x8 tA = mk8(*(const LAS u32x2*)(tmp + T_TINV + (lr * 16 + 4 * kq) * 2), (u32x2){0u, 0u});
        const bf16x8 akA = kq < 2 ? *(const LAS bf16x8*)(tmp + T_AAK + (lr * 16 + 8 * kq) * 2) : zero8();
#pragma unroll
        for (int cl = 0; cl < 2; ++cl) { const int ct = 2 * e + cl; const bf16x8 gA = kq < 2 ? *(const LAS bf16x8*)(tmp + T_AGT + ((16 * ct + lr) * 16 + 8 * kq) * 2) : zero8();
            const f32x4 wv = MFMA16(gA, tB, ((f32x4){0.f, 0.f, 0.f, 0.f}));
            u32x2 w; w.x = pk2(wv[0], wv[1]); w.y = pk2(wv[2], wv[3]); *(LAS u32x2*)(img + O_W + lr * RS + (16 * ct + 4 * kq) * 2) = w;
            const bf16x8 vB = kq < 2 ? *(const LAS bf16x8*)(img + O_VT + ((16 * ct + lr) * 16 + 8 * kq) * 2) : zero8();
            const f32x4 avd = MFMA16(akA, vB, ((f32x4){0.f, 0.f, 0.f, 0.f}));
            const bf16x8 avB = mk8((u32x2){pk2(avd[0], avd[1]), pk2(avd[2], avd[3])}, (u32x2){0u, 0u});
            const f32x4 ut = MFMA16(tA, avB, ((f32x4){0.f, 0.f, 0.f, 0.f}));
#pragma unroll
            for (int r = 0; r < 4; ++r) *(LAS float*)(img + O_UT + ((4 * kq + r) * 64 + 16 * ct + lr) * 4) = ut[r]; } }
}

template <bool P3>
__device__ __forceinline__ void stage2(LAS unsigned char* img, f32x4 (&hk)[4], f32x4 (&pk)[4], int wv, int lane, bf16_t* Yrow0, int d, int p0) {
    const int lr = lane & 15, kq = lane >> 4;
    const bf16x8 hB0 = mk8((u32x2){pk2(hk[0][0], hk[0][1]), pk2(hk[0][2], hk[0][3])}, (u32x2){pk2(hk[1][0], hk[1][1]), pk2(hk[1][2], hk[1][3])});
    const bf16x8 hB1 = mk8((u32x2){pk2(hk[2][0], hk[2][1]), pk2(hk[2][2], hk[2][3])}, (u32x2){pk2(hk[3][0], hk[3][1]), pk2(hk[3][2], hk[3][3])});
    const bf16x8 wA0 = mk8(*(const LAS u32x2*)(img + O_W + lr * RS + (4 * kq) * 2), *(const LAS u32x2*)(img + O_W + lr * RS + (16 + 4 * kq) * 2));
    const bf16x8 wA1 = mk8(*(const LAS u32x2*)(img + O_W + lr * RS + (32 + 4 * kq) * 2), *(const LAS u32x2*)(img + O_W + lr * RS + (48 + 4 * kq) * 2));
    f32x4 u;
#pragma unroll
    for (int r = 0; r < 4; ++r) u[r] = *(const LAS float*)(img + O_UT + ((4 * kq + r) * 64 + 16 * wv + lr) * 4);
    u = MFMA16(wA0, hB0, u); u = MFMA16(wA1, hB1, u);
    const bf16x8 uB = mk8((u32x2){pk2(u[0], u[1]), pk2(u[2], u[3])}, (u32x2){0u, 0u});
    const bf16x8 vB = kq < 2 ? *(const LAS bf16x8*)(img + O_VT + ((16 * wv + lr) * 16 + 8 * kq) * 2) : zero8();
    if (P3) {
        const bf16x8 qA0 = mk8(*(const LAS u32x2*)(img + O_QG + lr * RS + (4 * kq) * 2), *(const LAS u32x2*)(img + O_QG + lr * RS + (16 + 4 * kq) * 2));
        const bf16x8 qA1 = mk8(*(const LAS u32x2*)(img + O_QG + lr * RS + (32 + 4 * kq) * 2), *(const LAS u32x2*)(img + O_QG + lr * RS + (48 + 4 * kq) * 2));
        const bf16x8 bA = mk8(*(const LAS u32x2*)(img + O_AQB + (lr * 16 + 4 * kq) * 2), (u32x2){0u, 0u});
        const bf16x8 kA = kq < 2 ? *(const LAS bf16x8*)(img + O_AQK + (lr * 16 + 8 * kq) * 2) : zero8();
        f32x4 o = {0.f, 0.f, 0.f, 0.f};
        o = MFMA16(qA0, hB0, o); o = MFMA16(qA1, hB1, o); o = MFMA16(bA, uB, o); o = MFMA16(kA, vB, o);
#pragma unroll
        for (int r = 0; r < 4; ++r) { const int p = p0 + 4 * kq + r; const int tsc = d ? (SC - 1) - p : p; Yrow0[(size_t)tsc * 512 + 16 * wv + lr] = (bf16_t)f2bf(o[r]); }
    } else {
        const bf16x8 pB0 = mk8((u32x2){pk2(pk[0][0], pk[0][1]), pk2(pk[0][2], pk[0][3])}, (u32x2){pk2(pk[1][0], pk[1][1]), pk2(pk[1][2], pk[1][3])});
        const bf16x8 pB1 = mk8((u32x2){pk2(pk[2][0], pk[2][1]), pk2(pk[2][2], pk[2][3])}, (u32x2){pk2(pk[3][0], pk[3][1]), pk2(pk[3][2], pk[3][3])});
        f32x4 up = {0.f, 0.f, 0.f, 0.f}; up = MFMA16(wA0, pB0, up); up = MFMA16(wA1, pB1, up);
        const bf16x8 upB = mk8((u32x2){pk2(up[0], up[1]), pk2(up[2], up[3])}, (u32x2){0u, 0u});
#pragma unroll
        for (int kt = 0; kt < 4; ++kt) { const f32x4 gc = *(const LAS f32x4*)(img + O_GC + (16 * kt + 4 * kq) * 4);
            const bf16x8 bgA = mk8(*(const LAS u32x2*)(img + O_BGT + ((16 * kt + lr) * 16 + 4 * kq) * 2), (u32x2){0u, 0u});
            pk[kt] = MFMA16(bgA, upB, pk[kt]) * gc; }
    }
    asm volatile("" ::: "memory");
#pragma unroll
    for (int kt = 0; kt < 4; ++kt) { const f32x4 gc = *(const LAS f32x4*)(img + O_GC + (16 * kt + 4 * kq) * 4);
        const bf16x8 bgA = mk8(*(const LAS u32x2*)(img + O_BGT + ((16 * kt + lr) * 16 + 4 * kq) * 2), (u32x2){0u, 0u});
        const bf16x8 kgA = kq < 2 ? *(const LAS bf16x8*)(img + O_KGT + ((16 * kt + lr) * 16 + 8 * kq) * 2) : zero8();
        f32x4 hn = hk[kt]; hn = MFMA16(bgA, uB, hn); hn = MFMA16(kgA, vB, hn); hk[kt] = hn * gc; }
}

template <bool P3, int VAR = 0>
__device__ __forceinline__ void unit_pair(KArgs a, int j, int item, LAS unsigned char* lds, const bf16_t* PRW, const bf16_t* lora, float* PS, float* HS, bf16_t* Y0, bf16_t* Y1, bf16_t* BON, bf16_t* MIX, int tid) {
    const int lane = tid & 63, wid = __builtin_amdgcn_readfirstlane(tid >> 6), wk = wid >> 2, wv = wid & 3, lr = lane & 15, kq = lane >> 4;
    const int sc = item >> 3, h = item & 7, d = wk;
    const long sc_row0 = (long)sc * SC;
    const int unit = (sc * 8 + h) * 2 + d;
    LAS unsigned char* wl = lds + wk * WK_BYTES;
    LAS float* cst = (LAS float*)(wl + CST_OFF);
    const bf16_t* aupT = lora; const bf16_t* wupT = lora + (size_t)(1 + d) * 512 * 64;
    { const int t = tid & 255;
        for (int e = t; e < 640; e += 256) { const int which = e >> 6, cc = e & 63; float v;
            if (which < 5) v = 0.f;
            else if (which == 5) v = a->in[I_RWA0][j * 512 + 64 * h + cc];
            else if (which == 6) v = a->in[I_RWW0][(j * 2 + d) * 512 + 64 * h + cc];
            else if (which == 7) v = a->in[I_RWKK][j * 512 + 64 * h + cc];
            else if (which == 8) v = a->in[I_RWKA][j * 512 + 64 * h + cc];
            else v = a->in[I_RWRK][j * 512 + 64 * h + cc];
            cst[e] = v; } }
    f32x4 hk[4], pk[4];
#pragma unroll
    for (int kt = 0; kt < 4; ++kt) {
#pragma unroll
        for (int r = 0; r < 4; ++r) { const int k = 16 * kt + 4 * kq + r;
            hk[kt][r] = P3 ? HS[(size_t)unit * 4096 + k * 64 + 16 * wv + lr] : 0.f; pk[kt][r] = (k == 16 * wv + lr) ? 1.f : 0.f; } }
    const int s1 = wv & 1, e1 = wv >> 1;
    bf16_t* Yrow0 = (d == 0 ? Y0 : Y1) + sc_row0 * 512 + 64 * h;
    u32x4 rl[2][2]; u32x2 rk4[4], rr[2], rv[2];
    bf16x8 lwW[2][2], lwAp[2][2];
#pragma unroll
    for (int cl = 0; cl < 2; ++cl)
#pragma unroll
        for (int ks = 0; ks < 2; ++ks) { const size_t wo = (size_t)(64 * h + 16 * (2 * e1 + cl) + lr) * 64 + 32 * ks + 8 * kq; lwW[cl][ks] = *(const GAS bf16x8*)(wupT + wo); lwAp[cl][ks] = *(const GAS bf16x8*)(aupT + wo); }
    s1_issue<P3>(PRW, h, d, e1, sc_row0, 16 * s1, lane, rl, rk4, rr, rv);
    __syncthreads();
#pragma unroll 1
    for (int m = 0; m < SC / 32; ++m) {
        int ln = lane; asm volatile("" : "+v"(ln));
        if (!(VAR & 1)) stage1<P3, VAR>(h, d, s1, e1, sc_row0, 32 * m + 16 * s1, m + 1 < SC / 32, wl, PRW, aupT, lwAp, lwW, BON, ln, rl, rk4, rr, rv);
        __syncthreads();
        if (!(VAR & 2)) { asm volatile("" : "+v"(ln) :: "memory"); stage2<P3>(wl, hk, pk, wv, ln, Yrow0, d, 32 * m);
        stage2<P3>(wl + IMG_BYTES, hk, pk, wv, ln, Yrow0, d, 32 * m + 16); }
        asm volatile("" ::: "memory"); __syncthreads();
    }
    if (P3) {
        asm volatile("s_waitcnt vmcnt(0)" ::: "memory"); __syncthreads();
        const int ch = 64 * h + 8 * (tid & 7); float g[8], b[8];
        { const f32x4 g0 = *(const GAS f32x4*)(a->in[I_RWLNG] + j * 512 + ch), g1 = *(const GAS f32x4*)(a->in[I_RWLNG] + j * 512 + ch + 4), b0 = *(const GAS f32x4*)(a->in[I_RWLNB] + j * 512 + ch), b1 = *(const GAS f32x4*)(a->in[I_RWLNB] + j * 512 + ch + 4);
#pragma unroll
          for (int i = 0; i < 4; ++i) { g[i] = g0[i]; g[4 + i] = g1[i]; b[i] = b0[i]; b[4 + i] = b1[i]; } }
        for (int pass0 = 0; pass0 < SC / 64; pass0 += 4) {
            u32x4 ya[4], yb[4], bo[4], zz[4];
#pragma unroll
            for (int u = 0; u < 4; ++u) { const size_t row = (size_t)sc_row0 + (pass0 + u) * 64 + (tid >> 3); const size_t o = row * 512 + ch;
                ya[u] = *(const GAS u32x4*)(Y0 + o); yb[u] = *(const GAS u32x4*)(Y1 + o); bo[u] = *(const GAS u32x4*)(BON + o); zz[u] = *(const GAS u32x4*)(PRW + row * PRW_LD + 1664 + ch); }
#pragma unroll
            for (int u = 0; u < 4; ++u) { const size_t row = (size_t)sc_row0 + (pass0 + u) * 64 + (tid >> 3);
                float y0[8], y1[8], bn[8], z[8], ov[8];
                unpack8(ya[u], y0); unpack8(yb[u], y1); unpack8(bo[u], bn); unpack8(zz[u], z);
                float sm = 0.f;
#pragma unroll
                for (int i = 0; i < 8; ++i) { y0[i] += y1[i]; sm += y0[i]; }
                const float mean = reduce8(sm) * (1.f / 64.f); float sv = 0.f;
#pragma unroll
                for (int i = 0; i < 8; ++i) { y0[i] -= mean; sv += y0[i] * y0[i]; }
                const float rstd = 1.0f / sqrtf(reduce8(sv) * (1.f / 64.f) + 64e-5f);
#pragma unroll
                for (int i = 0; i < 8; ++i) ov[i] = (y0[i] * rstd * g[i] + b[i] + bn[i]) * siluf_(z[i]);
                *(GAS u32x4*)(MIX + row * 1024 + 512 + ch) = pack8(ov); } }
    }
    if (!P3) {
#pragma unroll
        for (int kt = 0; kt < 4; ++kt)
#pragma unroll
            for (int r = 0; r < 4; ++r) { const int k = 16 * kt + 4 * kq + r; HS[(size_t)unit * 4096 + k * 64 + 16 * wv + lr] = hk[kt][r]; PS[(size_t)unit * 4096 + k * 64 + 16 * wv + lr] = pk[kt][r]; } }
}

__device__ __forceinline__ void chain_states(int chain, LAS unsigned char* lds, const float* PS, float* HS, int tid) {
    int seq, h, d;
    if (chain < 16) { seq = 4; h = chain >> 1; d = chain & 1; } else { const int c = chain - 16; seq = c >> 4; h = (c >> 1) & 7; d = c & 1; }
    const int sc0 = seq < 4 ? seq * 16 : 64, n = seq < 4 ? 16 : 32;
    LAS float* cur = (LAS float*)lds;
    const int k = tid >> 3, vg = (tid & 7) * 8;
    { float z = 0.f; asm volatile("" : "+v"(z));
#pragma unroll
      for (int i = 0; i < 8; ++i) cur[k * 64 + vg + i] = z; }
    f32x4 pr[16], hs0, hs1;
    { const int sc = d ? sc0 + n - 1 : sc0; const size_t uo = (size_t)((sc * 8 + h) * 2 + d) * 4096;
      hs0 = *(const GAS f32x4*)(HS + uo + k * 64 + vg); hs1 = *(const GAS f32x4*)(HS + uo + k * 64 + vg + 4);
#pragma unroll
      for (int q = 0; q < 16; ++q) pr[q] = *(const GAS f32x4*)(PS + uo + k * 64 + 4 * q); }
    __syncthreads();
    for (int i = 0; i < n; ++i) { const int sc = d ? sc0 + n - 1 - i : sc0 + i; const size_t uo = (size_t)((sc * 8 + h) * 2 + d) * 4096;
        float acc[8] = {hs0[0], hs0[1], hs0[2], hs0[3], hs1[0], hs1[1], hs1[2], hs1[3]};
        f32x4 pc[16];
#pragma unroll
        for (int q = 0; q < 16; ++q) pc[q] = pr[q];
        if (i + 1 < n) { const int sn = d ? sc0 + n - 2 - i : sc0 + i + 1; const size_t un = (size_t)((sn * 8 + h) * 2 + d) * 4096;
            hs0 = *(const GAS f32x4*)(HS + un + k * 64 + vg); hs1 = *(const GAS f32x4*)(HS + un + k * 64 + vg + 4);
#pragma unroll
            for (int q = 0; q < 16; ++q) pr[q] = *(const GAS f32x4*)(PS + un + k * 64 + 4 * q); }
#pragma unroll
        for (int q = 0; q < 16; ++q) {
#pragma unroll
            for (int e = 0; e < 4; ++e) { const f32x4 c0 = *(const LAS f32x4*)(cur + (4 * q + e) * 64 + vg), c1 = *(const LAS f32x4*)(cur + (4 * q + e) * 64 + vg + 4); const float p = pc[q][e];
                acc[0] += p * c0[0]; acc[1] += p * c0[1]; acc[2] += p * c0[2]; acc[3] += p * c0[3]; acc[4] += p * c1[0]; acc[5] += p * c1[1]; acc[6] += p * c1[2]; acc[7] += p * c1[3]; } }
        const f32x4 o0 = *(const LAS f32x4*)(cur + k * 64 + vg), o1 = *(const LAS f32x4*)(cur + k * 64 + vg + 4);
        *(GAS f32x4*)(HS + uo + k * 64 + vg) = o0; *(GAS f32x4*)(HS + uo + k * 64 + vg + 4) = o1;
        __syncthreads();
        *(LAS f32x4*)(cur + k * 64 + vg) = (f32x4){acc[0], acc[1], acc[2], acc[3]}; *(LAS f32x4*)(cur + k * 64 + vg + 4) = (f32x4){acc[4], acc[5], acc[6], acc[7]};
        __syncthreads(); }
}
}

__device__ __forceinline__ int crow(int r, int hi) { return (r & 3) + 8 * (r >> 2) + 4 * hi; }
constexpr int AT_KSTR = 144;
constexpr int AT_VSTR = 128;
constexpr int AT_VOFF = 384 * AT_KSTR;
__device__ __forceinline__ float attn_mref2(KArgs a, int j) {
    int ln = lane_id(); float gqm = fabsf(a->in[I_ATQN][j * 64 + ln]), gkm = fabsf(a->in[I_ATKN][j * 64 + ln]);
#pragma unroll
    for (int o = 1; o < 64; o <<= 1) { gqm = fmaxf(gqm, __shfl_xor(gqm, o)); gkm = fmaxf(gkm, __shfl_xor(gkm, o)); }
    return __builtin_bit_cast(float, __builtin_amdgcn_readfirstlane(__builtin_bit_cast(int, 8.2f * gqm * gkm * 1.4426950408889634f))); }
__device__ __forceinline__ void lds_barrier() { asm volatile("s_waitcnt lgkmcnt(0)" ::: "memory"); __builtin_amdgcn_s_barrier(); asm volatile("" ::: "memory"); }
template <int AVAR = 0>
__device__ __forceinline__ void attn_unit(KArgs a, int j, int unit, LAS unsigned char* lds, const bf16_t* PO, bf16_t* MIX, const int tid, const float mref2) {
    const int qbg = unit >> 2, kvh = unit & 3;
    const int t0 = qbg * 128; const int row0 = t0 < TP ? (t0 & ~8191) : TP, Ls = t0 < TP ? 8192 : 16384;
    const int qb = (t0 - row0) >> 7, nb = Ls >> 7;
    const int lane = tid & 63, wid = __builtin_amdgcn_readfirstlane(tid >> 6), q = lane & 31, hi = lane >> 5;
    const float LOG2E = 1.4426950408889634f;
    u32x4 qraw[4];
    { const int item = wid, g = item >> 2, qi = item & 3, hh = 4 * kvh + g; const size_t qrow = (size_t)(t0 + 32 * qi + q);
#pragma unroll
        for (int ks = 0; ks < 4; ++ks) qraw[ks] = *(const GAS u32x4*)(PO + qrow * OD_N + 64 * hh + 16 * ks + 8 * hi); }
    if (!(AVAR & 1)) { const float* gk = a->in[I_ATKN] + j * 64; const float* gqs = a->in[I_ATQN] + j * 64; int tid_s = tid; asm volatile("" : "+v"(tid_s));
#pragma unroll
        for (int i = 0; i < 6; ++i) { const int id = i * 512 + tid_s, srel = id >> 3, ch = id & 7; const int kb = i >> 1; const int blk = qb - 1 + kb;
            if (blk >= 0 && blk < nb) { const bf16_t* ub = PO + (size_t)(row0 + blk * 128 + (i & 1) * 64) * OD_N + 1024 + 64 * kvh;
                const unsigned toff = (unsigned)((tid_s >> 3) * OD_N + 8 * ch);
                float kf[8]; unpack8(*(const GAS u32x4*)(ub + toff), kf); const u32x4 vraw = *(const GAS u32x4*)(ub + 256 + toff);
                float ss = 0.f;
#pragma unroll
                for (int e = 0; e < 8; ++e) ss += kf[e] * kf[e];
                ss = reduce8(ss); const float rstd = 1.0f / sqrtf(ss * (1.f / 64.f) + 1e-6f);
#pragma unroll
                for (int e = 0; e < 8; ++e) kf[e] = kf[e] * rstd * (gk[8 * ch + e] * gqs[8 * ch + e]);
                *(LAS u32x4*)(lds + srel * AT_KSTR + ch * 16) = pack8(kf);
                *(LAS u32x4*)(lds + AT_VOFF + srel * AT_VSTR + ((ch ^ (4 * ((srel >> 1) & 1))) * 16)) = vraw; }
            else { *(LAS u32x4*)(lds + srel * AT_KSTR + ch * 16) = u32x4{0u, 0u, 0u, 0u}; *(LAS u32x4*)(lds + AT_VOFF + srel * AT_VSTR + ch * 16) = u32x4{0u, 0u, 0u, 0u}; } } }
    lds_barrier();
    if (!(AVAR & 2))
#pragma unroll
    for (int it = 0; it < 2; ++it) { const int item = wid + 8 * it, g = item >> 2, qi = item & 3, hh = 4 * kvh + g;
        const size_t qrow = (size_t)(t0 + 32 * qi + q);
        bf16x8 qf[4];
        { float qv[4][8]; float ss = 0.f;
#pragma unroll
            for (int ks = 0; ks < 4; ++ks) { unpack8(qraw[ks], qv[ks]);
#pragma unroll
                for (int e = 0; e < 8; ++e) ss += qv[ks][e] * qv[ks][e]; }
            ss += __shfl_xor(ss, 32); const float sc = (1.0f / sqrtf(ss * (1.f / 64.f) + 1e-6f)) * 0.125f * LOG2E;
#pragma unroll
            for (int ks = 0; ks < 4; ++ks) { float w[8];
#pragma unroll
                for (int e = 0; e < 8; ++e) w[e] = qv[ks][e] * sc;
                qf[ks] = __builtin_bit_cast(bf16x8, pack8(w)); } }
        u32x2 zpre[8];
        const float slope2 = exp2f(-0.5f * (float)(hh + 1)) * LOG2E;
        const float sinkv = a->in[I_ATSINK][j * 16 + hh]; float lpart = 0.0f;
        f32x16 o0, o1;
#pragma unroll
        for (int r = 0; r < 16; ++r) { o0[r] = 0.f; o1[r] = 0.f; }
        const float tq0 = (float)(q - 4 * hi);
        const float v0f = qb >= 1 ? 1.0f : 0.0f, v2f = qb + 1 < nb ? 1.0f : 0.0f;
        LAS unsigned char* kp = lds + (32 * qi + q) * AT_KSTR + hi * 16;
        LAS unsigned char* vp0; LAS unsigned char* vp1;
        { const int qq = (lane & 15) >> 2, pp = lane & 3, dsub = (lane >> 4) & 1, sw = (qq >> 1) & 1;
          LAS unsigned char* vb = lds + AT_VOFF + (32 * qi + 4 * hi + qq) * AT_VSTR + (2 * dsub + (pp >> 1)) * 16 + 8 * (pp & 1);
          vp0 = vb + 64 * sw; vp1 = vb + 64 * (1 - sw); }
        const f32x16 cinit = {0.f, 0.f, 0.f, 0.f, 0.f, 0.f, 0.f, 0.f, 0.f, 0.f, 0.f, 0.f, 0.f, 0.f, 0.f, 0.f};
        const float Apos = slope2 * tq0 - mref2, Aneg = -slope2 * tq0 - mref2;
        bf16x8 kf[4];
#define AT_LOADK(t) do { _Pragma("unroll") for (int ks = 0; ks < 4; ++ks) kf[ks] = *(const LAS bf16x8*)(kp + (t) * (32 * AT_KSTR) + 32 * ks); } while (0)
#define AT_QK(p) do { p = __builtin_amdgcn_mfma_f32_32x32x16_bf16(kf[0], qf[0], cinit, 0, 0, 0); p = __builtin_amdgcn_mfma_f32_32x32x16_bf16(kf[1], qf[1], p, 0, 0, 0); \
                      p = __builtin_amdgcn_mfma_f32_32x32x16_bf16(kf[2], qf[2], p, 0, 0, 0); p = __builtin_amdgcn_mfma_f32_32x32x16_bf16(kf[3], qf[3], p, 0, 0, 0); } while (0)
        f32x16 pc; AT_LOADK(0); AT_QK(pc); AT_LOADK(1);
#pragma unroll
        for (int t = 0; t < ((AVAR & 4) ? 0 : 9); ++t) { const int D = t - 4;
            u32x4 va[2][2];
#pragma unroll
            for (int s = 0; s < 2; ++s)
#pragma unroll
                for (int dh = 0; dh < 2; ++dh) { LAS unsigned char* vpp = (dh ? vp1 : vp0) + (32 * t + 16 * s) * AT_VSTR;
                    const u32x2 lo = __builtin_bit_cast(u32x2, __builtin_amdgcn_ds_read_tr16_b64_v4i16((LAS v4i16_t*)vpp)), hi2 = __builtin_bit_cast(u32x2, __builtin_amdgcn_ds_read_tr16_b64_v4i16((LAS v4i16_t*)(vpp + 8 * AT_VSTR)));
                    va[s][dh] = u32x4{lo.x, lo.y, hi2.x, hi2.y}; }
            f32x16 pn;
            if (t + 1 < 9) { AT_QK(pn); if (t + 2 < 9) AT_LOADK(t + 2); }
            if (t == 5) {
#pragma unroll
                for (int rg = 0; rg < 4; ++rg)
#pragma unroll
                    for (int dt = 0; dt < 2; ++dt) zpre[2 * rg + dt] = *(const GAS u32x2*)(PO + qrow * OD_N + 1536 + 64 * hh + 32 * dt + 8 * rg + 4 * hi); }
            if (t == 7) {
                if (it == 0) { const int item1 = wid + 8, g1 = item1 >> 2, hh1 = 4 * kvh + g1;
#pragma unroll
                    for (int ks = 0; ks < 4; ++ks) qraw[ks] = *(const GAS u32x4*)(PO + qrow * OD_N + 64 * hh1 + 16 * ks + 8 * hi); } }
            float ps = 0.f;
#pragma unroll
            for (int r = 0; r < 16; ++r) { const int cr = (r & 3) + 8 * (r >> 2); const float c = (float)(32 * D + cr);
                float e;
                if (D > 0) e = __builtin_amdgcn_exp2f(__builtin_fmaf(slope2, -c, pc[r] + Apos));
                else if (D < 0) e = __builtin_amdgcn_exp2f(__builtin_fmaf(slope2, c, pc[r] + Aneg));
                else e = __builtin_amdgcn_exp2f(__builtin_fmaf(-slope2, fabsf(tq0 - c), pc[r]) - mref2);
                if (D == -4) e = (float)cr >= tq0 ? e : 0.f;
                if (D == 4) e = (float)cr <= tq0 ? e : 0.f;
                pc[r] = e; ps += e; }
            { const int kbt = (qi + t) >> 2; const float vm = kbt == 0 ? v0f : (kbt == 2 ? v2f : 1.0f); lpart += ps * vm; }
#pragma unroll
            for (int s = 0; s < 2; ++s) { float w[8];
#pragma unroll
                for (int e = 0; e < 8; ++e) w[e] = pc[8 * s + e];
                const bf16x8 pf = __builtin_bit_cast(bf16x8, pack8(w));
                o0 = __builtin_amdgcn_mfma_f32_32x32x16_bf16(__builtin_bit_cast(bf16x8, va[s][0]), pf, o0, 0, 0, 0);
                o1 = __builtin_amdgcn_mfma_f32_32x32x16_bf16(__builtin_bit_cast(bf16x8, va[s][1]), pf, o1, 0, 0, 0); }
            if (t + 1 < 9) pc = pn;
            asm volatile("" : "+v"(o0), "+v"(o1));
            __builtin_amdgcn_sched_barrier(0);
        }
#undef AT_LOADK
#undef AT_QK
        const float ltot = lpart + __shfl_xor(lpart, 32) + __builtin_amdgcn_exp2f(sinkv * LOG2E - mref2); const float inv = 1.0f / ltot;
#pragma unroll
        for (int rg = 0; rg < 4; ++rg) {
#pragma unroll
            for (int dt = 0; dt < 2; ++dt) { const int d0 = 32 * dt + 8 * rg + 4 * hi;
                const u32x2 zw = zpre[2 * rg + dt];
                const float z0 = bflo(zw.x), z1 = bfhi(zw.x), z2 = bflo(zw.y), z3 = bfhi(zw.y);
                const float v0 = (dt == 0 ? o0[4 * rg + 0] : o1[4 * rg + 0]) * inv * siluf_(z0), v1 = (dt == 0 ? o0[4 * rg + 1] : o1[4 * rg + 1]) * inv * siluf_(z1);
                const float v2 = (dt == 0 ? o0[4 * rg + 2] : o1[4 * rg + 2]) * inv * siluf_(z2), v3 = (dt == 0 ? o0[4 * rg + 3] : o1[4 * rg + 3]) * inv * siluf_(z3);
                u32x2 w; w.x = pk2(v0, v1); w.y = pk2(v2, v3); *(GAS u32x2*)(MIX + qrow * 1024 + 64 * hh + d0) = w; } }
    }
    lds_barrier();
}

#define PH_PROLOG KArgs a = opaque(a0); unsigned char* ws = a->ws; int tid_ = wave_s * 64 + lane_id(); asm volatile("" : "+v"(tid_)); int bx_ = blockIdx.x; asm volatile("" : "+s"(bx_)); \
    const int tid = tid_, lane = tid & 63, wave = __builtin_amdgcn_readfirstlane(tid >> 6); \
    const int G = gridDim.x, bx = bx_, gw = bx * NWAVES + wave, NGW = G * NWAVES; const int j = layer >> 1; (void)ws; (void)lane; (void)gw; (void)NGW; (void)j; (void)tid; \
    const float* xb0 = layer == 0 ? a->in[I_XP] : a->out; const float* xb1 = layer == 0 ? a->in[I_XS] : a->out + (size_t)TP * DM; (void)xb0; (void)xb1;
#define WSP(off) ((bf16_t*)(ws + (off)))

__device__ __forceinline__ void ph_even_prep(KArgs a0, LAS unsigned char* lds, int layer, int wave_s) { PH_PROLOG
    LAS float* scr = (LAS float*)(lds + wave * 16384);
    const float* win = a->in[I_EVWIN] + (size_t)j * DM * 3200; const float* wout = a->in[I_EVWOUT] + (size_t)j * DM * DM; const float* wglu = a->in[I_S5GLUW] + (size_t)j * 512 * 512;
    bf16_t* WIN = WSP(WS_WIN);
    constexpr int I1 = 16 * 100, I2 = 16 * 32, I3 = 8 * 16;
    for (int it = gw; it < I1 + I2 + I3; it += NGW) { int r = it;
        if (r < I1) { transpose_item(win, DM, 3200, WIN, scr, r, lane); continue; } r -= I1;
        if (r < I2) { transpose_item(wout, DM, DM, WSP(WS_WOUT), scr, r, lane); continue; } r -= I2;
        transpose_item(wglu, 512, 512, WSP(WS_WGLU), scr, r, lane); }
    { unsigned z = 0u; asm volatile("" : "+v"(z));
      for (int e = bx * 512 + tid; e < 128 * 1024 / 8; e += G * 512) *(GAS u32x4*)(WIN + (size_t)3200 * DM + (size_t)e * 8) = (u32x4){z, z, z, z}; }
    { bf16_t* lo = WSP(WS_LORA); const float* aup = a->in[I_RWAUP] + (size_t)j * 64 * 512; const float* wup = a->in[I_RWWUP] + (size_t)j * 2 * 64 * 512;
      for (int e = bx * 512 + tid; e < 3 * 512 * 64; e += G * 512) { const int which = e >> 15, hc = (e >> 6) & 511, i = e & 63;
          lo[e] = (bf16_t)f2bf(which == 0 ? aup[(size_t)i * 512 + hc] : wup[((size_t)(which - 1) * 64 + i) * 512 + hc]); } }
    __syncthreads();
    const bool spread = G >= 256;
    if (spread ? bx < 128 : bx < 32) s5_prep_group(a, j, spread ? bx >> 2 : bx, spread ? bx & 3 : 0, lds, WSP(WS_BMAT), WSP(WS_W2), tid);
    if (!spread && bx < 32) { s5_prep_group(a, j, bx, 1, lds, WSP(WS_BMAT), WSP(WS_W2), tid); s5_prep_group(a, j, bx, 2, lds, WSP(WS_BMAT), WSP(WS_W2), tid); s5_prep_group(a, j, bx, 3, lds, WSP(WS_BMAT), WSP(WS_W2), tid); }
    constexpr int R1 = 15360;
    const float* gain = a->in[I_EVNORM] + j * DM; bf16_t* XN = WSP(WS_A);
    int m0, m1, w0, wn;
    if (spread) { if (bx < 128) { m0 = 0; m1 = R1; w0 = bx * NWAVES + wave; wn = 128 * NWAVES; } else { m0 = R1; m1 = T; w0 = (bx - 128) * NWAVES + wave; wn = (G - 128) * NWAVES; } }
    else { m0 = 0; m1 = T; w0 = gw; wn = NGW; }
    for (int m = m0 + 2 * w0; m < m1; m += 2 * wn) rms_rows2_to_bf16(m < TP ? xb0 + (size_t)m * DM : xb1 + (size_t)(m - TP) * DM, m + 1 < TP ? xb0 + (size_t)(m + 1) * DM : xb1 + (size_t)(m + 1 - TP) * DM, gain, XN + (size_t)m * DM, XN + (size_t)(m + 1) * DM, lane);
}
__device__ __forceinline__ void ph_even_inproj(KArgs a0, LAS unsigned char* lds, int layer, int wave_s) { PH_PROLOG
    pg8::Gemm g{WSP(WS_A), WSP(WS_WIN), DM, DM, DM}; pg8::StaticOrder S; S.init(T, EV_N, G, bx); pg8::EpiEvenIn E{WSP(WS_UH), WSP(WS_ZS5), WSP(WS_PRW)}; pg8::gemm_phase(lds, g, S, E, tid);
}
__device__ __forceinline__ void ph_s5_hend(KArgs a0, LAS unsigned char* lds, int layer, int wave_s) { PH_PROLOG
    pg8::Gemm g{WSP(WS_UH), WSP(WS_BMAT), 256, 512, 256}; pg8::GroupedOrder S; S.init(32 * NINST / 256, NINST / 256, G, bx); pg8::EpiBf16 E{WSP(WS_A), 256}; pg8::gemm_phase(lds, g, S, E, tid);
}
__device__ __forceinline__ void ph_s5_carry_a(KArgs a0, LAS unsigned char* lds, int layer, int wave_s) { PH_PROLOG
    for (int u = gw; u < 96 * 64; u += NGW) s5_carry_seg<false>(a, j, u, WSP(WS_A), (float*)(ws + WS_A + 48 * MiB), WSP(WS_UH), lane);
    for (int u = gw; u < SH_NSEG * 2; u += NGW) shift_save_halo(WSP(WS_PRW), WSP(WS_BMAT), u, lane);
}
__device__ __forceinline__ void ph_s5_carry_b(KArgs a0, LAS unsigned char* lds, int layer, int wave_s) { PH_PROLOG
    for (int u = gw; u < 96 * 64; u += NGW) s5_carry_seg<true>(a, j, u, WSP(WS_A), (float*)(ws + WS_A + 48 * MiB), WSP(WS_UH), lane);
    for (int u = gw; u < SH_NSEG * 4; u += NGW) shift_rows(a, j, WSP(WS_PRW), WSP(WS_BMAT), u, lane);
}
__device__ __forceinline__ void ph_s5_out(KArgs a0, LAS unsigned char* lds, int layer, int wave_s) { PH_PROLOG
    pg8::Gemm g{WSP(WS_UH), WSP(WS_W2), 512, 512, 512}; pg8::GroupedOrder S; S.init(32 * NINST / 256, NINST / 256, G, bx); pg8::EpiS5Out E{WSP(WS_A + 48 * MiB)}; pg8::gemm_phase(lds, g, S, E, tid);
}
__device__ __forceinline__ void ph_glu(KArgs a0, LAS unsigned char* lds, int layer, int wave_s) { PH_PROLOG
    pg8::Gemm g{WSP(WS_A + 48 * MiB), WSP(WS_WGLU), 512, 512, 512}; pg8::StaticOrder S; S.init(T, 512, G, bx);
    pg8::EpiGlu E{WSP(WS_A + 48 * MiB), WSP(WS_ZS5), a->in[I_S5GLUB] + j * 512, WSP(WS_UH)}; pg8::gemm_phase(lds, g, S, E, tid);
}
__device__ __forceinline__ void ph_rwkv_p1(KArgs a0, LAS unsigned char* lds, int layer, int wave_s) { PH_PROLOG
    for (int it = bx; it < rw::NSC * 8; it += G) rw::unit_pair<false>(a, j, it, lds, WSP(WS_PRW), WSP(WS_LORA), (float*)(ws + WS_A), (float*)(ws + WS_RWH), nullptr, nullptr, nullptr, nullptr, tid);
}
#ifdef PROBE_V
__device__ __forceinline__ void ph_rwkv_probe(KArgs a0, LAS unsigned char* lds, int layer, int wave_s) { PH_PROLOG
    for (int it = bx; it < rw::NSC * 8; it += G) rw::unit_pair<false, PROBE_V>(a, j, it, lds, WSP(WS_PRW), WSP(WS_LORA), (float*)(ws + WS_A), (float*)(ws + WS_RWH), nullptr, nullptr, nullptr, nullptr, tid);
}
#endif
__device__ __forceinline__ void ph_rwkv_p2(KArgs a0, LAS unsigned char* lds, int layer, int wave_s) { PH_PROLOG
    const bool split = G == 256;
    if (bx < 80) for (int c = bx; c < 80; c += G) rw::chain_states(c, lds, (const float*)(ws + WS_A), (float*)(ws + WS_RWH), tid);
    pg8::Gemm g{WSP(WS_A + 48 * MiB), WSP(WS_WGLU), 512, 512, 512}; pg8::SpanOrder S; S.init(T, 512, G, bx);
    if (!split) { S.base = bx; S.stride = G; S.cnt = (384 - bx + G - 1) / G; }
    else if (bx >= 80) { S.base = bx - 80; S.stride = 176; S.cnt = 2; }
    else { S.base = 352 + (bx - 16); S.stride = 0; S.cnt = (bx >= 16 && bx < 48) ? 1 : 0; }
    pg8::EpiGlu E{WSP(WS_A + 48 * MiB), WSP(WS_ZS5), a->in[I_S5GLUB] + j * 512, WSP(WS_UH)}; pg8::gemm_phase(lds, g, S, E, tid);
}
__device__ __forceinline__ void ph_rwkv_p3(KArgs a0, LAS unsigned char* lds, int layer, int wave_s) { PH_PROLOG
    for (int it = bx; it < rw::NSC * 8; it += G) rw::unit_pair<true>(a, j, it, lds, WSP(WS_PRW), WSP(WS_LORA), nullptr, (float*)(ws + WS_RWH), WSP(WS_A), WSP(WS_A + 48 * MiB), WSP(WS_ZS5), WSP(WS_UH), tid);
}
__device__ __forceinline__ void ph_outproj(KArgs a0, LAS unsigned char* lds, int layer, int wave_s, size_t mix_off) { PH_PROLOG
    pg8::Gemm g{WSP(mix_off), WSP(WS_WOUT), DM, DM, DM}; pg8::StaticOrder S; S.init(T, DM, G, bx); pg8::EpiRes E{xb0, xb1, a->out}; pg8::gemm_phase(lds, g, S, E, tid);
}
__device__ __forceinline__ void ph_odd_prep(KArgs a0, LAS unsigned char* lds, int layer, int wave_s) { PH_PROLOG
    LAS float* scr = (LAS float*)(lds + wave * 16384);
    const float* win = a->in[I_ODWIN] + (size_t)j * DM * OD_N; const float* wout = a->in[I_ODWOUT] + (size_t)j * DM * DM;
    constexpr int I1 = 16 * 80, I2 = 16 * 32;
    for (int it = gw; it < I1 + I2; it += NGW) { int r = it;
        if (r < I1) { transpose_item(win, DM, OD_N, WSP(WS_WIN), scr, r, lane); continue; } r -= I1;
        transpose_item(wout, DM, DM, WSP(WS_WOUT), scr, r, lane); }
    const float* gain = a->in[I_ODNORM] + j * DM; bf16_t* XN = WSP(WS_A);
    for (int m = 2 * gw; m < T; m += 2 * NGW) rms_rows2_to_bf16(xb0 + (size_t)m * DM, xb0 + (size_t)(m + 1) * DM, gain, XN + (size_t)m * DM, XN + (size_t)(m + 1) * DM, lane);
}
__device__ __forceinline__ void ph_odd_inproj(KArgs a0, LAS unsigned char* lds, int layer, int wave_s) { PH_PROLOG
    pg8::Gemm g{WSP(WS_A), WSP(WS_WIN), DM, DM, DM}; pg8::StaticOrder S; S.init(T, OD_N, G, bx); pg8::EpiBf16 E{WSP(WS_UH), OD_N}; pg8::gemm_phase(lds, g, S, E, tid);
}
#ifdef PROBE_A
__device__ __forceinline__ void ph_attn_probe(KArgs a0, LAS unsigned char* lds, int layer, int wave_s) { PH_PROLOG
    const float mref2 = attn_mref2(a, j);
    for (int u = bx; u < (T / 128) * 4; u += G) attn_unit<PROBE_A>(a, j, u, lds, WSP(WS_UH), WSP(WS_A), tid, mref2);
}
#endif
__device__ __forceinline__ void ph_attn(KArgs a0, LAS unsigned char* lds, int layer, int wave_s) { PH_PROLOG
    const float mref2 = attn_mref2(a, j);
    for (int u = bx; u < (T / 128) * 4; u += G) attn_unit(a, j, u, lds, WSP(WS_UH), WSP(WS_A), tid, mref2);
}

__global__ void __launch_bounds__(NWAVES * 64, 2) trunk_fwd(Args args) {
    extern __shared__ __attribute__((aligned(16))) unsigned char lds_raw[];
    LAS unsigned char* lds = (LAS unsigned char*)lds_raw;
    KArgs a0 = (KArgs)__builtin_amdgcn_kernarg_segment_ptr();
    const int wave_s = __builtin_amdgcn_readfirstlane((int)threadIdx.x >> 6);
    for (int u = wave_s * 64 + lane_id(); u < (LDS_BYTES - LDSCTL_OFF) / 4; u += NWAVES * 64) ((LAS unsigned*)(lds + LDSCTL_OFF))[u] = 0u;
    __syncthreads();
    (void)xcd_barrier_post((unsigned*)(a0->ws + WS_CTL) + CW_BAR, (volatile LAS unsigned*)(lds + MISC_OFF) + 8, wave_s == 0 && lane_id() == 0);
    const int ph_lo = a0->ph_lo, ph_hi = a0->ph_hi;
    int ph = 0;
#ifndef DUPM
#define DUPM 0u
#endif
#define GRID_BAR() do { KArgs ab = opaque(a0); XcdBarrier bar_; bar_.bar = (unsigned*)(ab->ws + WS_CTL) + CW_BAR; bar_.x = xb_xcc_id(); bar_.st = (volatile LAS unsigned*)(lds + MISC_OFF) + 8; xcd_barrier(bar_, wave_s); } while (0)
#define RUN_PHASE(call) do { if (ph >= ph_lo && ph < ph_hi) { call; if ((DUPM >> kind) & 1u) { GRID_BAR(); call; } if (ph + 1 < ph_hi) GRID_BAR(); } ++ph; ++kind; } while (0)
#define EVEN_LAYER(L) do { const int layer = (L); int kind = 0; (void)kind; \
            RUN_PHASE(ph_even_prep(a0, lds, layer, wave_s)); \
            RUN_PHASE(ph_even_inproj(a0, lds, layer, wave_s)); \
            RUN_PHASE(ph_s5_hend(a0, lds, layer, wave_s)); \
            RUN_PHASE(ph_s5_carry_a(a0, lds, layer, wave_s)); \
            RUN_PHASE(ph_s5_carry_b(a0, lds, layer, wave_s)); \
            RUN_PHASE(ph_s5_out(a0, lds, layer, wave_s)); \
            RUN_PHASE(ph_rwkv_p1(a0, lds, layer, wave_s)); \
            RUN_PHASE(ph_rwkv_p2(a0, lds, layer, wave_s)); \
            RUN_PHASE(ph_rwkv_p3(a0, lds, layer, wave_s)); \
            RUN_PHASE(ph_outproj(a0, lds, layer, wave_s, WS_UH)); } while (0)
#ifdef PROBE_A
#define ATTN_PROBE() do { ph_attn_probe(a0, lds, layer, wave_s); GRID_BAR(); } while (0)
#else
#define ATTN_PROBE() do {} while (0)
#endif
#define ODD_LAYER(L) do { const int layer = (L); int kind = 10; (void)kind; \
            RUN_PHASE(ph_odd_prep(a0, lds, layer, wave_s)); \
            RUN_PHASE(ph_odd_inproj(a0, lds, layer, wave_s)); \
            ATTN_PROBE(); RUN_PHASE(ph_attn(a0, lds, layer, wave_s)); \
            RUN_PHASE(ph_outproj(a0, lds, layer, wave_s, WS_A)); } while (0)
    EVEN_LAYER(0); ODD_LAYER(1); EVEN_LAYER(2); ODD_LAYER(3);
#undef EVEN_LAYER
#undef ODD_LAYER
#undef RUN_PHASE
}
constexpr int N_PHASES = 28;

extern "C" void kernel_launch(void* const* d_in, const int* in_sizes, int n_in, void* d_out, int out_size, void* d_ws, size_t ws_size, hipStream_t stream) {
    static int grid = 0;
    if (grid == 0) {
        if (n_in != 31 || out_size != T * DM || ws_size < WS_END) { fprintf(stderr, "kernel_launch: unexpected problem: n_in %d out %d ws %zu (need %zu)\n", n_in, out_size, ws_size, (size_t)WS_END); grid = -1; return; }
        int dev = 0, cus = 0, per_cu = 0;
        if (hipGetDevice(&dev) != hipSuccess || hipDeviceGetAttribute(&cus, hipDeviceAttributeMultiprocessorCount, dev) != hipSuccess) { grid = -1; return; }
        if (hipFuncSetAttribute((const void*)trunk_fwd, hipFuncAttributeMaxDynamicSharedMemorySize, LDS_BYTES) != hipSuccess) { fprintf(stderr, "kernel_launch: hipFuncSetAttribute failed\n"); grid = -1; return; }
        if (hipOccupancyMaxActiveBlocksPerMultiprocessor(&per_cu, (const void*)trunk_fwd, NWAVES * 64, LDS_BYTES) != hipSuccess || per_cu < 1) { fprintf(stderr, "kernel_launch: occupancy query says %d blocks per CU\n", per_cu); (void)hipGetLastError(); grid = -1; return; }
        grid = cus;
    }
    if (grid < 0) return;
    if (hipMemsetAsync((char*)d_ws + WS_CTL, 0, CTL_ZERO_BYTES, stream) != hipSuccess) return;
    Args a{};
    for (int i = 0; i < 31; ++i) a.in[i] = (const float*)d_in[i];
    a.out = (float*)d_out; a.ws = (unsigned char*)d_ws; a.ph_lo = 0; a.ph_hi = N_PHASES;
    hipLaunchKernelGGL(trunk_fwd, dim3(grid), dim3(NWAVES * 64), LDS_BYTES, stream, a);
}
```

Before: 4.387 ms.

## Fuse residual and RMS-norm statistics into GEMM epilogues; restructure RWKV passes

The per-layer RMS norm pass goes away. Norm gains are folded into the transposed input weights. The out-projection epilogue now writes the bf16 residual plus partial sums of squares, and the next input GEMM applies a per-row 1/rms scale loaded into LDS. Residuals are kept in bf16 between layers instead of fp32, and weight transposes are overlapped with idle blocks in earlier phases. The RWKV passes are reorganised (a new fix_unit, extra buffers) and wave priorities are raised. This cuts full-activation memory passes but adds workspace and lowers the precision of the residual.

```diff
diff --git a/kernel.hip b/kernel.hip
--- a/kernel.hip
+++ b/kernel.hip
@@ -24,7 +24,7 @@
 constexpr int OD_N = 2560;
 
 constexpr size_t MiB = 1u << 20;
-constexpr size_t WS_CTL = 0, CTL_ZERO_BYTES = 1 * MiB;
+constexpr size_t WS_CTL = 0, CTL_ZERO_BYTES = 32 * 1024;
 constexpr size_t WS_WIN = 1 * MiB;
 constexpr size_t WS_WOUT = 8 * MiB;
 constexpr size_t WS_WGLU = 10 * MiB;
@@ -36,7 +36,15 @@
 constexpr size_t WS_PRW = 264 * MiB;
 constexpr size_t WS_LORA = 23 * MiB;
 constexpr size_t WS_RWH = 480 * MiB;
-constexpr size_t WS_END = 504 * MiB;
+constexpr size_t WS_MIXO = 360 * MiB;
+constexpr size_t WS_SSQ = 216 * MiB;
+constexpr size_t WS_WOUT2 = 504 * MiB;
+constexpr size_t WS_RSTD = 507 * MiB;
+constexpr size_t WS_E = 508 * MiB;
+constexpr size_t WS_PS = 604 * MiB;
+constexpr size_t WS_YB = 628 * MiB;
+constexpr size_t WS_BS = 676 * MiB;
+constexpr size_t WS_END = 680 * MiB;
 
 constexpr int CW_BAR = 4096;
 
@@ -62,6 +70,7 @@
 
 namespace pg8 {
 constexpr int BM = 256, BK = 64, HALF = 128, HTB = HALF * BK * 2, STAGE_BYTES = 8 * HTB, NXCD = 8, WGM = 8;
+constexpr int RS_LDS_OFF = 8 * HTB + 1024;
 __host__ __device__ __forceinline__ int lds_byte(int r, int c) { const int st = (r >> 4) * 2 + (c >> 5), rr = r & 15, cc = c & 31, ob = rr * 64 + cc * 2; return st * 1024 + (ob ^ (((ob >> 9) & 1) << 5)); }
 __host__ __device__ __forceinline__ void stage_rc(int b, int& R, int& C) { const int st = b / 1024, sb = b % 1024, swz = sb ^ (((sb >> 9) & 1) << 5); R = (st >> 1) * 16 + swz / 64; C = (st & 1) * 32 + (swz % 64) / 2; }
 __host__ __device__ __forceinline__ int perm32(int rho) { const int n = rho >> 4, i = rho & 15; return 8 * (i >> 2) + 4 * n + (i & 3); }
@@ -89,43 +98,40 @@
     __device__ bool next(int i, Unit& u) const { const int L = i * G + c; if (L >= nM) return false; u.pm = L; u.pn = 0; u.pb = L / per; return true; }
 };
 
-template <class T> __device__ __forceinline__ void acc_zero(T& acc) {
-#pragma unroll
-    for (int a = 0; a < 2; ++a)
-#pragma unroll
-        for (int b = 0; b < 2; ++b)
-#pragma unroll
-            for (int m = 0; m < 4; ++m)
-#pragma unroll
-                for (int n = 0; n < 2; ++n) acc[a][b][m][n] = (f32x4){0.f, 0.f, 0.f, 0.f}; }
 struct EpiBf16 {
-    static constexpr bool PERM = true;
+    static constexpr bool PERM = true; static constexpr bool ROWSCALE = false;
     bf16_t* O; int ldc;
-    __device__ __forceinline__ void init(f32x4 (&acc)[2][2][4][2], const Unit&, int, int, int, int) const { acc_zero(acc); }
-    __device__ __forceinline__ void operator()(const f32x4 (&acc)[2][2][4][2], const Unit& u, int wr, int wc, int fr, int fq) const {
+    __device__ __forceinline__ void operator()(const f32x4 (&acc)[2][2][4][2], const Unit& u, int wr, int wc, int fr, int fq) const { float sc[2][4];
+#pragma unroll
+        for (int ai = 0; ai < 2; ++ai)
+#pragma unroll
+            for (int m = 0; m < 4; ++m) sc[ai][m] = 1.0f;
+        scaled(acc, u, wr, wc, fr, fq, sc); }
+    __device__ __forceinline__ void scaled(const f32x4 (&acc)[2][2][4][2], const Unit& u, int wr, int wc, int fr, int fq, const float (&sc)[2][4]) const {
         const int row0 = u.pm * BM + wr * 64 + fr, col0 = u.pn * BM + wc * 32 + 8 * fq;
 #pragma unroll
         for (int ai = 0; ai < 2; ++ai)
 #pragma unroll
             for (int m = 0; m < 4; ++m) { bf16_t* rowp = O + (size_t)(row0 + ai * HALF + m * 16) * ldc + col0;
 #pragma unroll
-                for (int bj = 0; bj < 2; ++bj) { const f32x4 v0 = acc[ai][bj][m][0], v1 = acc[ai][bj][m][1];
+                for (int bj = 0; bj < 2; ++bj) { const f32x4 v0 = acc[ai][bj][m][0] * sc[ai][m], v1 = acc[ai][bj][m][1] * sc[ai][m];
                     u32x4 w; w.x = pk2(v0[0], v0[1]); w.y = pk2(v0[2], v0[3]); w.z = pk2(v1[0], v1[1]); w.w = pk2(v1[2], v1[3]);
                     *(u32x4*)(rowp + bj * HALF) = w; } }
     }
 };
+struct EpiBf16S : EpiBf16 { static constexpr bool ROWSCALE = true; const float* rs; };
 struct EpiEvenIn {
     static constexpr bool PERM = true;
-    bf16_t* UH; bf16_t* ZS5; bf16_t* PRW;
-    __device__ __forceinline__ void init(f32x4 (&acc)[2][2][4][2], const Unit&, int, int, int, int) const { acc_zero(acc); }
-    __device__ __forceinline__ void operator()(const f32x4 (&acc)[2][2][4][2], const Unit& u, int wr, int wc, int fr, int fq) const {
+    static constexpr bool ROWSCALE = true;
+    bf16_t* UH; bf16_t* ZS5; bf16_t* PRW; const float* rs;
+    __device__ __forceinline__ void scaled(const f32x4 (&acc)[2][2][4][2], const Unit& u, int wr, int wc, int fr, int fq, const float (&sc)[2][4]) const {
         const int row0 = u.pm * BM + wr * 64 + fr, col0 = u.pn * BM + wc * 32 + 8 * fq;
 #pragma unroll
         for (int ai = 0; ai < 2; ++ai)
 #pragma unroll
             for (int m = 0; m < 4; ++m) { const int row = row0 + ai * HALF + m * 16;
 #pragma unroll
-                for (int bj = 0; bj < 2; ++bj) { const f32x4 v0 = acc[ai][bj][m][0], v1 = acc[ai][bj][m][1]; const int col = col0 + bj * HALF;
+                for (int bj = 0; bj < 2; ++bj) { const f32x4 v0 = acc[ai][bj][m][0] * sc[ai][m], v1 = acc[ai][bj][m][1] * sc[ai][m]; const int col = col0 + bj * HALF;
                     u32x4 w; w.x = pk2(v0[0], v0[1]); w.y = pk2(v0[2], v0[3]); w.z = pk2(v1[0], v1[1]); w.w = pk2(v1[2], v1[3]);
                     bf16_t* p;
                     if (u.pn < 2) p = UH + ((size_t)((col >> 4) * NINST + (row >> 4)) * 512 + (row & 15) * 16 + (col & 15));
@@ -135,9 +141,9 @@
     }
 };
 struct EpiS5Out {
+    static constexpr bool ROWSCALE = false;
     static constexpr bool PERM = true;
     bf16_t* YG;
-    __device__ __forceinline__ void init(f32x4 (&acc)[2][2][4][2], const Unit&, int, int, int, int) const { acc_zero(acc); }
     __device__ __forceinline__ void operator()(const f32x4 (&acc)[2][2][4][2], const Unit& u, int wr, int wc, int fr, int fq) const {
         const int row0 = u.pm * BM + wr * 64 + fr, col0 = wc * 32 + 8 * fq;
 #pragma unroll
@@ -151,9 +157,9 @@
     }
 };
 struct EpiGlu {
+    static constexpr bool ROWSCALE = false;
     static constexpr bool PERM = true;
     const bf16_t* YG; const bf16_t* ZS5; const float* bias; bf16_t* MIX;
-    __device__ __forceinline__ void init(f32x4 (&acc)[2][2][4][2], const Unit&, int, int, int, int) const { acc_zero(acc); }
     __device__ __forceinline__ void operator()(const f32x4 (&acc)[2][2][4][2], const Unit& u, int wr, int wc, int fr, int fq) const {
         const int row0 = u.pm * BM + wr * 64 + fr, col0 = u.pn * BM + wc * 32 + 8 * fq;
 #pragma unroll
@@ -171,29 +177,48 @@
     }
 };
 struct EpiRes {
-    static constexpr bool PERM = false;
-    const float* b0; const float* b1; float* out;
-    __device__ __forceinline__ void init(f32x4 (&acc)[2][2][4][2], const Unit& u, int wr, int wc, int fr, int fq) const {
-        const int row0 = u.pm * BM + wr * 64 + fr, col0 = u.pn * BM + wc * 32 + 4 * fq;
-#pragma unroll
-        for (int ai = 0; ai < 2; ++ai)
-#pragma unroll
-            for (int m = 0; m < 4; ++m) { const int row = row0 + ai * HALF + m * 16; const float* bp = (row < TP ? b0 + (size_t)row * DM : b1 + (size_t)(row - TP) * DM) + col0;
-#pragma unroll
-                for (int bj = 0; bj < 2; ++bj)
-#pragma unroll
-                    for (int n = 0; n < 2; ++n) acc[ai][bj][m][n] = *(const f32x4*)(bp + bj * HALF + n * 16); }
-    }
+    static constexpr bool ROWSCALE = false;
+    static constexpr bool PERM = true;
+    const float* b0; const float* b1; const bf16_t* XRin; float* out; bf16_t* XR; float* SSQ;
+    __device__ __forceinline__ void emit(const f32x4 o0, const f32x4 o1, int row, int col, float& ss) const {
+        if (out) { float* op = out + (size_t)row * DM + col; *(f32x4*)op = o0; *(f32x4*)(op + 4) = o1; }
+        else { ss += ((o0[0] * o0[0] + o0[1] * o0[1]) + (o0[2] * o0[2] + o0[3] * o0[3])) + ((o1[0] * o1[0] + o1[1] * o1[1]) + (o1[2] * o1[2] + o1[3] * o1[3]));
+            u32x4 w; w.x = pk2(o0[0], o0[1]); w.y = pk2(o0[2], o0[3]); w.z = pk2(o1[0], o1[1]); w.w = pk2(o1[2], o1[3]); *(u32x4*)(XR + (size_t)row * DM + col) = w; } }
     __device__ __forceinline__ void operator()(const f32x4 (&acc)[2][2][4][2], const Unit& u, int wr, int wc, int fr, int fq) const {
-        const int row0 = u.pm * BM + wr * 64 + fr, col0 = u.pn * BM + wc * 32 + 4 * fq;
-#pragma unroll
-        for (int ai = 0; ai < 2; ++ai)
-#pragma unroll
-            for (int m = 0; m < 4; ++m) { const int row = row0 + ai * HALF + m * 16; float* op = out + (size_t)row * DM + col0;
-#pragma unroll
-                for (int bj = 0; bj < 2; ++bj)
-#pragma unroll
-                    for (int n = 0; n < 2; ++n) *(f32x4*)(op + bj * HALF + n * 16) = acc[ai][bj][m][n]; }
+        const int row0 = u.pm * BM + wr * 64 + fr, col0 = u.pn * BM + wc * 32 + 8 * fq;
+        if (b0) {
+#pragma unroll
+            for (int ai = 0; ai < 2; ++ai) { f32x4 pre[4][2][2];
+#pragma unroll
+                for (int m = 0; m < 4; ++m) { const int row = row0 + ai * HALF + m * 16; const float* bp = (row < TP ? b0 + (size_t)row * DM : b1 + (size_t)(row - TP) * DM) + col0;
+#pragma unroll
+                    for (int bj = 0; bj < 2; ++bj)
+#pragma unroll
+                        for (int n = 0; n < 2; ++n) pre[m][bj][n] = *(const f32x4*)(bp + bj * HALF + n * 4); }
+#pragma unroll
+                for (int m = 0; m < 4; ++m) { const int row = row0 + ai * HALF + m * 16; float ss = 0.f;
+#pragma unroll
+                    for (int bj = 0; bj < 2; ++bj) emit(pre[m][bj][0] + acc[ai][bj][m][0], pre[m][bj][1] + acc[ai][bj][m][1], row, col0 + bj * HALF, ss);
+                    if (!out) SSQ[(size_t)row * 64 + 16 * u.pn + 4 * wc + fq] = ss; }
+                asm volatile("" ::: "memory"); }
+        } else {
+            u32x4 pre[2][4][2];
+#pragma unroll
+            for (int ai = 0; ai < 2; ++ai)
+#pragma unroll
+                for (int m = 0; m < 4; ++m)
+#pragma unroll
+                    for (int bj = 0; bj < 2; ++bj) pre[ai][m][bj] = *(const u32x4*)(XRin + (size_t)(row0 + ai * HALF + m * 16) * DM + col0 + bj * HALF);
+#pragma unroll
+            for (int ai = 0; ai < 2; ++ai)
+#pragma unroll
+                for (int m = 0; m < 4; ++m) { const int row = row0 + ai * HALF + m * 16; float ss = 0.f;
+#pragma unroll
+                    for (int bj = 0; bj < 2; ++bj) { float b[8]; unpack8(pre[ai][m][bj], b);
+                        const f32x4 o0 = (f32x4){b[0], b[1], b[2], b[3]} + acc[ai][bj][m][0], o1 = (f32x4){b[4], b[5], b[6], b[7]} + acc[ai][bj][m][1];
+                        emit(o0, o1, row, col0 + bj * HALF, ss); }
+                    if (!out) SSQ[(size_t)row * 64 + 16 * u.pn + 4 * wc + fq] = ss; }
+        }
     }
 };
 
@@ -224,8 +249,17 @@
 #define PG8_SCHED __builtin_amdgcn_sched_barrier(0)
     Unit cur, nxt; int ui = 0;
     if (!S.next(0, cur)) return;
+#define PG8_RS(unit_, par_) do { if constexpr (Epi::ROWSCALE) { if (wid < 4) __builtin_amdgcn_global_load_lds((const unsigned*)(E.rs + (size_t)(unit_).pm * BM + wid * 64 + lane), (LAS unsigned*)(lds + RS_LDS_OFF + (par_) * 1024 + wid * 256), 4, 0, 0); } } while (0)
+    PG8_RS(cur, 0);
     f32x4 acc[2][2][4][2];
-    E.init(acc, cur, wr, wc, fr, fq);
+#pragma unroll
+    for (int a = 0; a < 2; ++a)
+#pragma unroll
+        for (int b = 0; b < 2; ++b)
+#pragma unroll
+            for (int m = 0; m < 4; ++m)
+#pragma unroll
+                for (int n = 0; n < 2; ++n) acc[a][b][m][n] = (f32x4){0.f, 0.f, 0.f, 0.f};
     bf16x8 At[4][2], B0[2][2], B1[2][2];
     const char* cA = (const char*)g.A + (size_t)cur.pm * tstepA; const char* cB = (const char*)g.Bt + (size_t)cur.pb * tstepB;
     PG8_STAGE(PG8_SB(0, 0), cB, voffB); PG8_STAGE(PG8_SB(0, 1), cB + hstepB, voffB); PG8_STAGE(PG8_SA(0, 0), cA, voffA); PG8_STAGE(PG8_SA(0, 1), cA + hstepA, voffA);
@@ -253,9 +287,23 @@
         }
         PG8_WAIT_V(0);
         if (wr == 0) PG8_BAR;
-        E(acc, cur, wr, wc, fr, fq);
+        if constexpr (Epi::ROWSCALE) { float sc[2][4];
+#pragma unroll
+            for (int ai = 0; ai < 2; ++ai)
+#pragma unroll
+                for (int m = 0; m < 4; ++m) sc[ai][m] = *(const LAS float*)(lds + RS_LDS_OFF + (ui & 1) * 1024 + (wr * 64 + fr + ai * HALF + m * 16) * 4);
+            E.scaled(acc, cur, wr, wc, fr, fq, sc); }
+        else E(acc, cur, wr, wc, fr, fq);
         if (!has_next) break;
-        E.init(acc, nxt, wr, wc, fr, fq);
+        PG8_RS(nxt, (ui + 1) & 1);
+#pragma unroll
+        for (int a = 0; a < 2; ++a)
+#pragma unroll
+            for (int b = 0; b < 2; ++b)
+#pragma unroll
+                for (int m = 0; m < 4; ++m)
+#pragma unroll
+                    for (int n = 0; n < 2; ++n) acc[a][b][m][n] = (f32x4){0.f, 0.f, 0.f, 0.f};
         cur = nxt; cA = nA; cB = nB; ++ui;
         if (wr == 1) PG8_BAR;
     }
@@ -271,6 +319,7 @@
 #undef PG8_WAIT_L
 #undef PG8_BAR
 #undef PG8_SCHED
+#undef PG8_RS
 }
 }
 
@@ -347,10 +396,13 @@
 enum { I_XP = 0, I_XS, I_EVNORM, I_EVWIN, I_S5ARE, I_S5AIM, I_S5LOGDT, I_S5BRE, I_S5BIM, I_S5CRE, I_S5CIM, I_S5D, I_S5GLUW, I_S5GLUB, I_RWMU, I_RWW0, I_RWWUP, I_RWA0, I_RWAUP,
        I_RWKK, I_RWKA, I_RWRK, I_RWLNG, I_RWLNB, I_EVWOUT, I_ODNORM, I_ODWIN, I_ATQN, I_ATKN, I_ATSINK, I_ODWOUT };
 
-__device__ __forceinline__ void transpose_item(const float* W, int K, int N, bf16_t* WT, LAS float* scr, int item, int lane) {
+__device__ __forceinline__ void transpose_item(const float* W, int K, int N, bf16_t* WT, LAS float* scr, int item, int lane, const float* gain = nullptr) {
     const int nblk = N / 32, kb = item / nblk, nb = item % nblk, k0 = 64 * kb, n0 = 32 * nb;
-#pragma unroll 8
-    for (int i = 0; i < 32; ++i) { const int kk = 2 * i + (lane >> 5); scr[kk * 33 + (lane & 31)] = W[(size_t)(k0 + kk) * N + n0 + (lane & 31)]; }
+    float wv[32];
+#pragma unroll
+    for (int i = 0; i < 32; ++i) { const int kk = 2 * i + (lane >> 5); wv[i] = W[(size_t)(k0 + kk) * N + n0 + (lane & 31)]; }
+#pragma unroll
+    for (int i = 0; i < 32; ++i) { const int kk = 2 * i + (lane >> 5); const float gv = gain ? gain[k0 + kk] : 1.0f; scr[kk * 33 + (lane & 31)] = wv[i] * gv; }
     asm volatile("s_waitcnt lgkmcnt(0)" ::: "memory");
     const int c = lane & 7;
 #pragma unroll
@@ -360,19 +412,26 @@
     asm volatile("s_waitcnt lgkmcnt(0)" ::: "memory");
 }
 
-__device__ __forceinline__ void rms_rows2_to_bf16(const float* xrow0, const float* xrow1, const float* gain, bf16_t* orow0, bf16_t* orow1, int lane) {
-    const GAS f32x4* xr0 = (const GAS f32x4*)xrow0 + lane; const GAS f32x4* xr1 = (const GAS f32x4*)xrow1 + lane; const GAS f32x4* gr = (const GAS f32x4*)gain + lane;
+__device__ __forceinline__ void raw_rows2_to_bf16(const float* xrow0, const float* xrow1, bf16_t* orow0, bf16_t* orow1, float* rstd0, float* rstd1, int lane) {
+    const GAS f32x4* xr0 = (const GAS f32x4*)xrow0 + lane; const GAS f32x4* xr1 = (const GAS f32x4*)xrow1 + lane;
     f32x4 v0[4], v1[4]; float s0 = 0.f, s1 = 0.f;
 #pragma unroll
     for (int j = 0; j < 4; ++j) { v0[j] = xr0[64 * j]; v1[j] = xr1[64 * j]; }
 #pragma unroll
     for (int j = 0; j < 4; ++j) { s0 += (v0[j].x * v0[j].x + v0[j].y * v0[j].y) + (v0[j].z * v0[j].z + v0[j].w * v0[j].w); s1 += (v1[j].x * v1[j].x + v1[j].y * v1[j].y) + (v1[j].z * v1[j].z + v1[j].w * v1[j].w); }
     const float r0 = 1.0f / sqrtf(wave_sum_fast(s0) * (1.f / DM) + 1e-6f), r1 = 1.0f / sqrtf(wave_sum_fast(s1) * (1.f / DM) + 1e-6f);
+    if (lane == 0) { *rstd0 = r0; *rstd1 = r1; }
     GAS u32x2* o0 = (GAS u32x2*)orow0 + lane; GAS u32x2* o1 = (GAS u32x2*)orow1 + lane;
 #pragma unroll
-    for (int j = 0; j < 4; ++j) { const f32x4 gg = gr[64 * j]; u32x2 w;
-        w.x = pk2(v0[j].x * r0 * gg.x, v0[j].y * r0 * gg.y); w.y = pk2(v0[j].z * r0 * gg.z, v0[j].w * r0 * gg.w); o0[64 * j] = w;
-        w.x = pk2(v1[j].x * r1 * gg.x, v1[j].y * r1 * gg.y); w.y = pk2(v1[j].z * r1 * gg.z, v1[j].w * r1 * gg.w); o1[64 * j] = w; }
+    for (int j = 0; j < 4; ++j) { u32x2 w;
+        w.x = pk2(v0[j].x, v0[j].y); w.y = pk2(v0[j].z, v0[j].w); o0[64 * j] = w;
+        w.x = pk2(v1[j].x, v1[j].y); w.y = pk2(v1[j].z, v1[j].w); o1[64 * j] = w; }
+}
+__device__ __forceinline__ void rstd_from_ssq(const float* SSQ, float* RSTD, int t0, int tstep) {
+    const int sub = t0 & 15;
+    for (int row = t0 >> 4; row < T; row += tstep >> 4) { const f32x4 a = *(const GAS f32x4*)(SSQ + (size_t)row * 64 + 4 * sub);
+        float ssum = (a[0] + a[1]) + (a[2] + a[3]); ssum += dpp_f<0xB1>(ssum); ssum += dpp_f<0x4E>(ssum); ssum += dpp_f<0x141>(ssum); ssum += dpp_f<0x140>(ssum);
+        if (sub == 0) RSTD[row] = 1.0f / sqrtf(ssum * (1.f / DM) + 1e-6f); }
 }
 
 __device__ __forceinline__ void s5_prep_group(KArgs a, int j, int g, int part, LAS unsigned char* lds, bf16_t* Bmat, bf16_t* W2, const int tid) {
@@ -495,6 +554,7 @@
             if (cg == 1) { ss = reduce8(ss); if ((lane & 7) == 0) *(GAS float*)((GAS bf16_t*)PRW + (size_t)(t0 + r0 + u) * PRW_LD + 2176 + 2 * (lane >> 3)) = 1.0f / fmaxf(sqrtf(ss), 1e-12f); } } }
 }
 
+__device__ __forceinline__ void lds_barrier() { asm volatile("s_waitcnt lgkmcnt(0)" ::: "memory"); __builtin_amdgcn_s_barrier(); asm volatile("" ::: "memory"); }
 namespace rw {
 constexpr int SC = 512, NSC = T / SC, NUNIT = NSC * 16;
 constexpr int WK_BYTES = 65536, IMG_BYTES = 16384;
@@ -523,7 +583,7 @@
 constexpr int BSP_OFF = 64256;
 
 template <bool P3, int VAR = 0>
-__device__ __forceinline__ void stage1(int h, int d, int s, int e, long sc_row0, int p0, bool nxt, LAS unsigned char* wl, const bf16_t* PRW, const bf16_t* aupT, const bf16x8 (&lwAp)[2][2], const bf16x8 (&lwW)[2][2], bf16_t* BON,
+__device__ __forceinline__ void stage1(int h, int d, int s, int e, long sc_row0, int p0, bool nxt, LAS unsigned char* wl, const bf16_t* PRW, const bf16_t* aupT, const bf16x8 (&lwAp)[2][2], const bf16x8 (&lwW)[2][2], bf16_t* BON, float* BS,
                                        int lane, u32x4 (&rl)[2][2], u32x2 (&rk4)[4], u32x2 (&rr)[2], u32x2 (&rv)[2]) {
     LAS unsigned char* img = wl + s * IMG_BYTES; LAS unsigned char* tmp = wl + TMP_OFF + s * TMP_BYTES; const LAS float* cst = (const LAS float*)(wl + CST_OFF);
     LAS float* bsp = (LAS float*)(wl + BSP_OFF) + s * 32;
@@ -586,7 +646,8 @@
         asm volatile("" ::: "memory"); }
     if (P3) { bs += __shfl_xor(bs, 16); bs += __shfl_xor(bs, 32); if (kq == 0) bsp[e * 16 + lr] = bs; }
     __syncthreads();
-    if (P3 && d == 0) { const float bt = bsp[lr] + bsp[16 + lr];
+    if (P3 && d == 0 && BS) { if (e == 0 && kq == 0) BS[row * 8 + h] = bsp[lr] + bsp[16 + lr]; }
+    else if (P3 && d == 0) { const float bt = bsp[lr] + bsp[16 + lr];
 #pragma unroll
         for (int cl = 0; cl < 2; ++cl) { const int c0 = 16 * (2 * e + cl) + 4 * kq; u32x2 w; w.x = pk2(bt * vx[4 * cl], bt * vx[4 * cl + 1]); w.y = pk2(bt * vx[4 * cl + 2], bt * vx[4 * cl + 3]); *(GAS u32x2*)(BON + row * 512 + 64 * h + c0) = w; } }
     if (e == 0) {
@@ -654,8 +715,8 @@
             for (int r = 0; r < 4; ++r) *(LAS float*)(img + O_UT + ((4 * kq + r) * 64 + 16 * ct + lr) * 4) = ut[r]; } }
 }
 
-template <bool P3>
-__device__ __forceinline__ void stage2(LAS unsigned char* img, f32x4 (&hk)[4], f32x4 (&pk)[4], int wv, int lane, bf16_t* Yrow0, int d, int p0) {
+template <bool P3, bool EM = false>
+__device__ __forceinline__ void stage2(LAS unsigned char* img, f32x4 (&hk)[4], f32x4 (&pk)[4], int wv, int lane, bf16_t* Yrow0, int d, int p0, bf16_t* Erow0 = nullptr) {
     const int lr = lane & 15, kq = lane >> 4;
     const bf16x8 hB0 = mk8((u32x2){pk2(hk[0][0], hk[0][1]), pk2(hk[0][2], hk[0][3])}, (u32x2){pk2(hk[1][0], hk[1][1]), pk2(hk[1][2], hk[1][3])});
     const bf16x8 hB1 = mk8((u32x2){pk2(hk[2][0], hk[2][1]), pk2(hk[2][2], hk[2][3])}, (u32x2){pk2(hk[3][0], hk[3][1]), pk2(hk[3][2], hk[3][3])});
@@ -672,10 +733,22 @@
         const bf16x8 qA1 = mk8(*(const LAS u32x2*)(img + O_QG + lr * RS + (32 + 4 * kq) * 2), *(const LAS u32x2*)(img + O_QG + lr * RS + (48 + 4 * kq) * 2));
         const bf16x8 bA = mk8(*(const LAS u32x2*)(img + O_AQB + (lr * 16 + 4 * kq) * 2), (u32x2){0u, 0u});
         const bf16x8 kA = kq < 2 ? *(const LAS bf16x8*)(img + O_AQK + (lr * 16 + 8 * kq) * 2) : zero8();
+        const int tsc_o = d ? (SC - 1) - (p0 + lr) : (p0 + lr);
         f32x4 o = {0.f, 0.f, 0.f, 0.f};
-        o = MFMA16(qA0, hB0, o); o = MFMA16(qA1, hB1, o); o = MFMA16(bA, uB, o); o = MFMA16(kA, vB, o);
-#pragma unroll
-        for (int r = 0; r < 4; ++r) { const int p = p0 + 4 * kq + r; const int tsc = d ? (SC - 1) - p : p; Yrow0[(size_t)tsc * 512 + 16 * wv + lr] = (bf16_t)f2bf(o[r]); }
+        o = MFMA16(hB0, qA0, o); o = MFMA16(hB1, qA1, o); o = MFMA16(uB, bA, o); o = MFMA16(vB, kA, o);
+        { u32x2 w; w.x = pk2(o[0], o[1]); w.y = pk2(o[2], o[3]); *(GAS u32x2*)(Yrow0 + (size_t)tsc_o * 512 + 16 * wv + 4 * kq) = w; }
+        if (EM) {
+            const bf16x8 pB0 = mk8((u32x2){pk2(pk[0][0], pk[0][1]), pk2(pk[0][2], pk[0][3])}, (u32x2){pk2(pk[1][0], pk[1][1]), pk2(pk[1][2], pk[1][3])});
+            const bf16x8 pB1 = mk8((u32x2){pk2(pk[2][0], pk[2][1]), pk2(pk[2][2], pk[2][3])}, (u32x2){pk2(pk[3][0], pk[3][1]), pk2(pk[3][2], pk[3][3])});
+            f32x4 up = {0.f, 0.f, 0.f, 0.f}; up = MFMA16(wA0, pB0, up); up = MFMA16(wA1, pB1, up);
+            const bf16x8 upB = mk8((u32x2){pk2(up[0], up[1]), pk2(up[2], up[3])}, (u32x2){0u, 0u});
+            f32x4 ev = {0.f, 0.f, 0.f, 0.f};
+            ev = MFMA16(pB0, qA0, ev); ev = MFMA16(pB1, qA1, ev); ev = MFMA16(upB, bA, ev);
+            { u32x2 w; w.x = pk2(ev[0], ev[1]); w.y = pk2(ev[2], ev[3]); *(GAS u32x2*)(Erow0 + (size_t)tsc_o * 512 + 16 * wv + 4 * kq) = w; }
+#pragma unroll
+            for (int kt = 0; kt < 4; ++kt) { const f32x4 gc = *(const LAS f32x4*)(img + O_GC + (16 * kt + 4 * kq) * 4);
+                const bf16x8 bgA = mk8(*(const LAS u32x2*)(img + O_BGT + ((16 * kt + lr) * 16 + 4 * kq) * 2), (u32x2){0u, 0u});
+                pk[kt] = MFMA16(bgA, upB, pk[kt]) * gc; } }
     } else {
         const bf16x8 pB0 = mk8((u32x2){pk2(pk[0][0], pk[0][1]), pk2(pk[0][2], pk[0][3])}, (u32x2){pk2(pk[1][0], pk[1][1]), pk2(pk[1][2], pk[1][3])});
         const bf16x8 pB1 = mk8((u32x2){pk2(pk[2][0], pk[2][1]), pk2(pk[2][2], pk[2][3])}, (u32x2){pk2(pk[3][0], pk[3][1]), pk2(pk[3][2], pk[3][3])});
@@ -694,8 +767,8 @@
         f32x4 hn = hk[kt]; hn = MFMA16(bgA, uB, hn); hn = MFMA16(kgA, vB, hn); hk[kt] = hn * gc; }
 }
 
-template <bool P3, int VAR = 0>
-__device__ __forceinline__ void unit_pair(KArgs a, int j, int item, LAS unsigned char* lds, const bf16_t* PRW, const bf16_t* lora, float* PS, float* HS, bf16_t* Y0, bf16_t* Y1, bf16_t* BON, bf16_t* MIX, int tid) {
+template <bool P3, int VAR = 0, bool EM = false>
+__device__ __forceinline__ void unit_pair(KArgs a, int j, int item, LAS unsigned char* lds, const bf16_t* PRW, const bf16_t* lora, float* PS, float* HS, bf16_t* Y0, bf16_t* Y1, bf16_t* BON, bf16_t* MIX, int tid, bf16_t* E0 = nullptr, bf16_t* E1 = nullptr, float* BS = nullptr) {
     const int lane = tid & 63, wid = __builtin_amdgcn_readfirstlane(tid >> 6), wk = wid >> 2, wv = wid & 3, lr = lane & 15, kq = lane >> 4;
     const int sc = item >> 3, h = item & 7, d = wk;
     const long sc_row0 = (long)sc * SC;
@@ -717,9 +790,9 @@
     for (int kt = 0; kt < 4; ++kt) {
 #pragma unroll
         for (int r = 0; r < 4; ++r) { const int k = 16 * kt + 4 * kq + r;
-            hk[kt][r] = P3 ? HS[(size_t)unit * 4096 + k * 64 + 16 * wv + lr] : 0.f; pk[kt][r] = (k == 16 * wv + lr) ? 1.f : 0.f; } }
+            hk[kt][r] = (P3 && !EM) ? HS[(size_t)unit * 4096 + k * 64 + 16 * wv + lr] : 0.f; pk[kt][r] = (k == 16 * wv + lr) ? 1.f : 0.f; } }
     const int s1 = wv & 1, e1 = wv >> 1;
-    bf16_t* Yrow0 = (d == 0 ? Y0 : Y1) + sc_row0 * 512 + 64 * h;
+    bf16_t* Yrow0 = (d == 0 ? Y0 : Y1) + sc_row0 * 512 + 64 * h; bf16_t* Erow0 = EM ? (d == 0 ? E0 : E1) + sc_row0 * 512 + 64 * h : nullptr;
     u32x4 rl[2][2]; u32x2 rk4[4], rr[2], rv[2];
     bf16x8 lwW[2][2], lwAp[2][2];
 #pragma unroll
@@ -731,13 +804,13 @@
 #pragma unroll 1
     for (int m = 0; m < SC / 32; ++m) {
         int ln = lane; asm volatile("" : "+v"(ln));
-        if (!(VAR & 1)) stage1<P3, VAR>(h, d, s1, e1, sc_row0, 32 * m + 16 * s1, m + 1 < SC / 32, wl, PRW, aupT, lwAp, lwW, BON, ln, rl, rk4, rr, rv);
+        if (!(VAR & 1)) stage1<P3, VAR>(h, d, s1, e1, sc_row0, 32 * m + 16 * s1, m + 1 < SC / 32, wl, PRW, aupT, lwAp, lwW, BON, BS, ln, rl, rk4, rr, rv);
         __syncthreads();
-        if (!(VAR & 2)) { asm volatile("" : "+v"(ln) :: "memory"); stage2<P3>(wl, hk, pk, wv, ln, Yrow0, d, 32 * m);
-        stage2<P3>(wl + IMG_BYTES, hk, pk, wv, ln, Yrow0, d, 32 * m + 16); }
+        if (!(VAR & 2)) { asm volatile("" : "+v"(ln) :: "memory"); stage2<P3, EM>(wl, hk, pk, wv, ln, Yrow0, d, 32 * m, Erow0);
+        stage2<P3, EM>(wl + IMG_BYTES, hk, pk, wv, ln, Yrow0, d, 32 * m + 16, Erow0); }
         asm volatile("" ::: "memory"); __syncthreads();
     }
-    if (P3) {
+    if (P3 && !EM) {
         asm volatile("s_waitcnt vmcnt(0)" ::: "memory"); __syncthreads();
         const int ch = 64 * h + 8 * (tid & 7); float g[8], b[8];
         { const f32x4 g0 = *(const GAS f32x4*)(a->in[I_RWLNG] + j * 512 + ch), g1 = *(const GAS f32x4*)(a->in[I_RWLNG] + j * 512 + ch + 4), b0 = *(const GAS f32x4*)(a->in[I_RWLNB] + j * 512 + ch), b1 = *(const GAS f32x4*)(a->in[I_RWLNB] + j * 512 + ch + 4);
@@ -763,11 +836,11 @@
                 for (int i = 0; i < 8; ++i) ov[i] = (y0[i] * rstd * g[i] + b[i] + bn[i]) * siluf_(z[i]);
                 *(GAS u32x4*)(MIX + row * 1024 + 512 + ch) = pack8(ov); } }
     }
-    if (!P3) {
+    if (!P3 || EM) { float* hsb = HS + (size_t)unit * 4096 + 16 * wv; float* psb = PS + (size_t)unit * 4096 + 16 * wv; int l2 = lane; asm volatile("" : "+v"(l2)); const unsigned hoff = (unsigned)(4 * (l2 >> 4) * 64 + (l2 & 15));
 #pragma unroll
         for (int kt = 0; kt < 4; ++kt)
 #pragma unroll
-            for (int r = 0; r < 4; ++r) { const int k = 16 * kt + 4 * kq + r; HS[(size_t)unit * 4096 + k * 64 + 16 * wv + lr] = hk[kt][r]; PS[(size_t)unit * 4096 + k * 64 + 16 * wv + lr] = pk[kt][r]; } }
+            for (int r = 0; r < 4; ++r) { hsb[hoff + (16 * kt + r) * 64] = hk[kt][r]; psb[hoff + (16 * kt + r) * 64] = pk[kt][r]; } }
 }
 
 __device__ __forceinline__ void chain_states(int chain, LAS unsigned char* lds, const float* PS, float* HS, int tid) {
@@ -805,6 +878,64 @@
         *(LAS f32x4*)(cur + k * 64 + vg) = (f32x4){acc[0], acc[1], acc[2], acc[3]}; *(LAS f32x4*)(cur + k * 64 + vg + 4) = (f32x4){acc[4], acc[5], acc[6], acc[7]};
         __syncthreads(); }
 }
+
+__device__ __forceinline__ float reduce16(float x) { x += dpp_f<0xB1>(x); x += dpp_f<0x4E>(x); x += dpp_f<0x141>(x); x += dpp_f<0x140>(x); return x; }
+__device__ __forceinline__ void fix_unit(KArgs a, int j, int item, LAS unsigned char* lds, const bf16_t* PRW, const float* HS, const bf16_t* Y0, const bf16_t* Y1, const bf16_t* E0, const bf16_t* E1, const float* BS, bf16_t* MIX, int tid) {
+    const int lane = tid & 63, wid = __builtin_amdgcn_readfirstlane(tid >> 6), lr = lane & 15, kq = lane >> 4;
+    const int sc = item >> 3, h = item & 7; const long row0 = (long)sc * SC;
+    LAS float* gl = (LAS float*)lds; LAS unsigned char* fr = lds + 512;
+    lds_barrier();
+    if (tid < 64) { gl[tid] = a->in[I_RWLNG][j * 512 + 64 * h + tid]; gl[64 + tid] = a->in[I_RWLNB][j * 512 + 64 * h + tid]; }
+#pragma unroll
+    for (int q = 0; q < 2; ++q) { const int f = 2 * wid + q, d = f >> 3, vt = (f >> 1) & 3, ks = f & 1; float fv[8];
+        const float* hp = HS + (size_t)((sc * 8 + h) * 2 + d) * 4096 + 16 * (lr >> 2) + (lr & 3) + 4 * vt;
+#pragma unroll
+        for (int e = 0; e < 8; ++e) fv[e] = hp[(32 * ks + 8 * kq + e) * 64];
+        *(LAS u32x4*)(fr + 1024 * f + 16 * lane) = pack8(fv); }
+    lds_barrier();
+    size_t row[2]; bf16x8 eB[2][2][2]; u32x4 yf[2][2], yb[2][2], vw[2][2], zw[2][2]; float bon[2];
+#define FX_LOAD(bf, tile_) do { row[bf] = (size_t)(row0 + 16 * (tile_) + lr); \
+        _Pragma("unroll") for (int d = 0; d < 2; ++d) _Pragma("unroll") for (int ks = 0; ks < 2; ++ks) eB[bf][d][ks] = *(const GAS bf16x8*)((d == 0 ? E0 : E1) + row[bf] * 512 + 64 * h + 32 * ks + 8 * kq); \
+        _Pragma("unroll") for (int hf = 0; hf < 2; ++hf) { const size_t o_ = row[bf] * 512 + 64 * h + 16 * kq + 8 * hf; yf[bf][hf] = *(const GAS u32x4*)(Y0 + o_); yb[bf][hf] = *(const GAS u32x4*)(Y1 + o_); \
+            vw[bf][hf] = *(const GAS u32x4*)(PRW + row[bf] * PRW_LD + 1024 + 64 * h + 16 * kq + 8 * hf); zw[bf][hf] = *(const GAS u32x4*)(PRW + row[bf] * PRW_LD + 1664 + 64 * h + 16 * kq + 8 * hf); } \
+        bon[bf] = BS[row[bf] * 8 + h]; } while (0)
+    FX_LOAD(0, wid);
+#pragma unroll
+    for (int it = 0; it < SC / 16 / NWAVES; ++it) { const int cb = it & 1;
+        if (it + 1 < SC / 16 / NWAVES) FX_LOAD(cb ^ 1, wid + NWAVES * (it + 1));
+        asm volatile("" ::: "memory");
+        f32x4 acc[4];
+#pragma unroll
+        for (int hf = 0; hf < 2; ++hf) { float y0[8], y1[8]; unpack8(yf[cb][hf], y0); unpack8(yb[cb][hf], y1);
+#pragma unroll
+            for (int i = 0; i < 8; ++i) acc[2 * hf + (i >> 2)][i & 3] = y0[i] + y1[i]; }
+#pragma unroll
+        for (int vt = 0; vt < 4; ++vt)
+#pragma unroll
+            for (int d = 0; d < 2; ++d)
+#pragma unroll
+                for (int ks = 0; ks < 2; ++ks) acc[vt] = MFMA16(*(const LAS bf16x8*)(fr + 1024 * (8 * d + 2 * vt + ks) + 16 * lane), eB[cb][d][ks], acc[vt]);
+        float sm = 0.f;
+#pragma unroll
+        for (int vt = 0; vt < 4; ++vt) sm += (acc[vt][0] + acc[vt][1]) + (acc[vt][2] + acc[vt][3]);
+        sm += __shfl_xor(sm, 16); sm += __shfl_xor(sm, 32); const float mean = sm * (1.f / 64.f);
+        float sv = 0.f;
+#pragma unroll
+        for (int vt = 0; vt < 4; ++vt)
+#pragma unroll
+            for (int r = 0; r < 4; ++r) { const float t = acc[vt][r] - mean; acc[vt][r] = t; sv += t * t; }
+        sv += __shfl_xor(sv, 16); sv += __shfl_xor(sv, 32); const float rstd = 1.0f / sqrtf(sv * (1.f / 64.f) + 64e-5f);
+#pragma unroll
+        for (int hf = 0; hf < 2; ++hf) { float vv[8], zz[8], ov[8]; unpack8(vw[cb][hf], vv); unpack8(zw[cb][hf], zz);
+            const f32x4 g0 = *(const LAS f32x4*)(gl + 16 * kq + 8 * hf), g1 = *(const LAS f32x4*)(gl + 16 * kq + 8 * hf + 4), b0 = *(const LAS f32x4*)(gl + 64 + 16 * kq + 8 * hf), b1 = *(const LAS f32x4*)(gl + 64 + 16 * kq + 8 * hf + 4);
+#pragma unroll
+            for (int i = 0; i < 8; ++i) { const int vt = 2 * hf + (i >> 2), r = i & 3; const float gg = i < 4 ? g0[i & 3] : g1[i & 3], bb = i < 4 ? b0[i & 3] : b1[i & 3];
+                ov[i] = (acc[vt][r] * rstd * gg + bb + bon[cb] * vv[i]) * siluf_(zz[i]); }
+            *(GAS u32x4*)(MIX + row[cb] * 1024 + 512 + 64 * h + 16 * kq + 8 * hf) = pack8(ov); }
+        asm volatile("" ::: "memory");
+    }
+#undef FX_LOAD
+}
 }
 
 __device__ __forceinline__ int crow(int r, int hi) { return (r & 3) + 8 * (r >> 2) + 4 * hi; }
@@ -816,7 +947,6 @@
 #pragma unroll
     for (int o = 1; o < 64; o <<= 1) { gqm = fmaxf(gqm, __shfl_xor(gqm, o)); gkm = fmaxf(gkm, __shfl_xor(gkm, o)); }
     return __builtin_bit_cast(float, __builtin_amdgcn_readfirstlane(__builtin_bit_cast(int, 8.2f * gqm * gkm * 1.4426950408889634f))); }
-__device__ __forceinline__ void lds_barrier() { asm volatile("s_waitcnt lgkmcnt(0)" ::: "memory"); __builtin_amdgcn_s_barrier(); asm volatile("" ::: "memory"); }
 template <int AVAR = 0>
 __device__ __forceinline__ void attn_unit(KArgs a, int j, int unit, LAS unsigned char* lds, const bf16_t* PO, bf16_t* MIX, const int tid, const float mref2) {
     const int qbg = unit >> 2, kvh = unit & 3;
@@ -949,28 +1079,35 @@
     const float* win = a->in[I_EVWIN] + (size_t)j * DM * 3200; const float* wout = a->in[I_EVWOUT] + (size_t)j * DM * DM; const float* wglu = a->in[I_S5GLUW] + (size_t)j * 512 * 512;
     bf16_t* WIN = WSP(WS_WIN);
     constexpr int I1 = 16 * 100, I2 = 16 * 32, I3 = 8 * 16;
-    for (int it = gw; it < I1 + I2 + I3; it += NGW) { int r = it;
-        if (r < I1) { transpose_item(win, DM, 3200, WIN, scr, r, lane); continue; } r -= I1;
+    const bool pre = layer != 0 && G == 256;
+    const bool split = layer != 0 && G >= 256 && !pre;
+    const int tgw = split ? (bx - 128) * NWAVES + wave : gw, tng = split ? (G - 128) * NWAVES : NGW, tbx = split ? bx - 128 : bx, tG = split ? G - 128 : G;
+    if (!split || bx >= 128) {
+    for (int it = tgw; it < I1 + I2 + I3; it += tng) { int r = it;
+        if (r < I1) { transpose_item(win, DM, 3200, WIN, scr, r, lane, a->in[I_EVNORM] + j * DM); continue; } r -= I1;
         if (r < I2) { transpose_item(wout, DM, DM, WSP(WS_WOUT), scr, r, lane); continue; } r -= I2;
         transpose_item(wglu, 512, 512, WSP(WS_WGLU), scr, r, lane); }
     { unsigned z = 0u; asm volatile("" : "+v"(z));
-      for (int e = bx * 512 + tid; e < 128 * 1024 / 8; e += G * 512) *(GAS u32x4*)(WIN + (size_t)3200 * DM + (size_t)e * 8) = (u32x4){z, z, z, z}; }
+      for (int e = tbx * 512 + tid; e < 128 * 1024 / 8; e += tG * 512) *(GAS u32x4*)(WIN + (size_t)3200 * DM + (size_t)e * 8) = (u32x4){z, z, z, z}; }
     { bf16_t* lo = WSP(WS_LORA); const float* aup = a->in[I_RWAUP] + (size_t)j * 64 * 512; const float* wup = a->in[I_RWWUP] + (size_t)j * 2 * 64 * 512;
-      for (int e = bx * 512 + tid; e < 3 * 512 * 64; e += G * 512) { const int which = e >> 15, hc = (e >> 6) & 511, i = e & 63;
+      for (int e = tbx * 512 + tid; e < 3 * 512 * 64; e += tG * 512) { const int which = e >> 15, hc = (e >> 6) & 511, i = e & 63;
           lo[e] = (bf16_t)f2bf(which == 0 ? aup[(size_t)i * 512 + hc] : wup[((size_t)(which - 1) * 64 + i) * 512 + hc]); } }
+    }
     __syncthreads();
     const bool spread = G >= 256;
-    if (spread ? bx < 128 : bx < 32) s5_prep_group(a, j, spread ? bx >> 2 : bx, spread ? bx & 3 : 0, lds, WSP(WS_BMAT), WSP(WS_W2), tid);
+    if (!pre && (spread ? bx < 128 : bx < 32)) s5_prep_group(a, j, spread ? bx >> 2 : bx, spread ? bx & 3 : 0, lds, WSP(WS_BMAT), WSP(WS_W2), tid);
     if (!spread && bx < 32) { s5_prep_group(a, j, bx, 1, lds, WSP(WS_BMAT), WSP(WS_W2), tid); s5_prep_group(a, j, bx, 2, lds, WSP(WS_BMAT), WSP(WS_W2), tid); s5_prep_group(a, j, bx, 3, lds, WSP(WS_BMAT), WSP(WS_W2), tid); }
+    float* RSTD = (float*)(ws + WS_RSTD);
+    if (layer != 0) { if (!split || bx >= 128) rstd_from_ssq((const float*)(ws + WS_SSQ), RSTD, tbx * 512 + tid, tG * 512); return; }
     constexpr int R1 = 15360;
-    const float* gain = a->in[I_EVNORM] + j * DM; bf16_t* XN = WSP(WS_A);
+    bf16_t* XR = (bf16_t*)a->out;
     int m0, m1, w0, wn;
     if (spread) { if (bx < 128) { m0 = 0; m1 = R1; w0 = bx * NWAVES + wave; wn = 128 * NWAVES; } else { m0 = R1; m1 = T; w0 = (bx - 128) * NWAVES + wave; wn = (G - 128) * NWAVES; } }
     else { m0 = 0; m1 = T; w0 = gw; wn = NGW; }
-    for (int m = m0 + 2 * w0; m < m1; m += 2 * wn) rms_rows2_to_bf16(m < TP ? xb0 + (size_t)m * DM : xb1 + (size_t)(m - TP) * DM, m + 1 < TP ? xb0 + (size_t)(m + 1) * DM : xb1 + (size_t)(m + 1 - TP) * DM, gain, XN + (size_t)m * DM, XN + (size_t)(m + 1) * DM, lane);
+    for (int m = m0 + 2 * w0; m < m1; m += 2 * wn) raw_rows2_to_bf16(m < TP ? xb0 + (size_t)m * DM : xb1 + (size_t)(m - TP) * DM, m + 1 < TP ? xb0 + (size_t)(m + 1) * DM : xb1 + (size_t)(m + 1 - TP) * DM, XR + (size_t)m * DM, XR + (size_t)(m + 1) * DM, RSTD + m, RSTD + m + 1, lane);
 }
 __device__ __forceinline__ void ph_even_inproj(KArgs a0, LAS unsigned char* lds, int layer, int wave_s) { PH_PROLOG
-    pg8::Gemm g{WSP(WS_A), WSP(WS_WIN), DM, DM, DM}; pg8::StaticOrder S; S.init(T, EV_N, G, bx); pg8::EpiEvenIn E{WSP(WS_UH), WSP(WS_ZS5), WSP(WS_PRW)}; pg8::gemm_phase(lds, g, S, E, tid);
+    pg8::Gemm g{(const bf16_t*)a->out, WSP(WS_WIN), DM, DM, DM}; pg8::StaticOrder S; S.init(T, EV_N, G, bx); pg8::EpiEvenIn E{WSP(WS_UH), WSP(WS_ZS5), WSP(WS_PRW), (const float*)(ws + WS_RSTD)}; pg8::gemm_phase(lds, g, S, E, tid);
 }
 __device__ __forceinline__ void ph_s5_hend(KArgs a0, LAS unsigned char* lds, int layer, int wave_s) { PH_PROLOG
     pg8::Gemm g{WSP(WS_UH), WSP(WS_BMAT), 256, 512, 256}; pg8::GroupedOrder S; S.init(32 * NINST / 256, NINST / 256, G, bx); pg8::EpiBf16 E{WSP(WS_A), 256}; pg8::gemm_phase(lds, g, S, E, tid);
@@ -985,13 +1122,18 @@
 }
 __device__ __forceinline__ void ph_s5_out(KArgs a0, LAS unsigned char* lds, int layer, int wave_s) { PH_PROLOG
     pg8::Gemm g{WSP(WS_UH), WSP(WS_W2), 512, 512, 512}; pg8::GroupedOrder S; S.init(32 * NINST / 256, NINST / 256, G, bx); pg8::EpiS5Out E{WSP(WS_A + 48 * MiB)}; pg8::gemm_phase(lds, g, S, E, tid);
+    if (G == 256 && bx >= 128) { LAS float* scr = (LAS float*)(lds + wave * 16384);
+        const float* win = a->in[I_ODWIN] + (size_t)j * DM * OD_N; const float* wout = a->in[I_ODWOUT] + (size_t)j * DM * DM; constexpr int I1 = 16 * 80, I2 = 16 * 32;
+        for (int it = (bx - 128) * NWAVES + wave; it < I1 + I2; it += 128 * NWAVES) { if (it < I1) transpose_item(win, DM, OD_N, WSP(WS_WIN), scr, it, lane, a->in[I_ODNORM] + j * DM); else transpose_item(wout, DM, DM, WSP(WS_WOUT2), scr, it - I1, lane); } }
 }
 __device__ __forceinline__ void ph_glu(KArgs a0, LAS unsigned char* lds, int layer, int wave_s) { PH_PROLOG
     pg8::Gemm g{WSP(WS_A + 48 * MiB), WSP(WS_WGLU), 512, 512, 512}; pg8::StaticOrder S; S.init(T, 512, G, bx);
     pg8::EpiGlu E{WSP(WS_A + 48 * MiB), WSP(WS_ZS5), a->in[I_S5GLUB] + j * 512, WSP(WS_UH)}; pg8::gemm_phase(lds, g, S, E, tid);
 }
 __device__ __forceinline__ void ph_rwkv_p1(KArgs a0, LAS unsigned char* lds, int layer, int wave_s) { PH_PROLOG
-    for (int it = bx; it < rw::NSC * 8; it += G) rw::unit_pair<false>(a, j, it, lds, WSP(WS_PRW), WSP(WS_LORA), (float*)(ws + WS_A), (float*)(ws + WS_RWH), nullptr, nullptr, nullptr, nullptr, tid);
+    if (wave >= 4) __builtin_amdgcn_s_setprio(1);
+    for (int it = bx; it < rw::NSC * 8; it += G) rw::unit_pair<true, 0, true>(a, j, it, lds, WSP(WS_PRW), WSP(WS_LORA), (float*)(ws + WS_PS), (float*)(ws + WS_RWH), WSP(WS_A), WSP(WS_YB), nullptr, nullptr, tid, WSP(WS_E), WSP(WS_E + 48 * MiB), (float*)(ws + WS_BS));
+    __builtin_amdgcn_s_setprio(0);
 }
 #ifdef PROBE_V
 __device__ __forceinline__ void ph_rwkv_probe(KArgs a0, LAS unsigned char* lds, int layer, int wave_s) { PH_PROLOG
@@ -1000,7 +1142,7 @@
 #endif
 __device__ __forceinline__ void ph_rwkv_p2(KArgs a0, LAS unsigned char* lds, int layer, int wave_s) { PH_PROLOG
     const bool split = G == 256;
-    if (bx < 80) for (int c = bx; c < 80; c += G) rw::chain_states(c, lds, (const float*)(ws + WS_A), (float*)(ws + WS_RWH), tid);
+    if (bx < 80) for (int c = bx; c < 80; c += G) rw::chain_states(c, lds, (const float*)(ws + WS_PS), (float*)(ws + WS_RWH), tid);
     pg8::Gemm g{WSP(WS_A + 48 * MiB), WSP(WS_WGLU), 512, 512, 512}; pg8::SpanOrder S; S.init(T, 512, G, bx);
     if (!split) { S.base = bx; S.stride = G; S.cnt = (384 - bx + G - 1) / G; }
     else if (bx >= 80) { S.base = bx - 80; S.stride = 176; S.cnt = 2; }
@@ -1008,33 +1150,39 @@
     pg8::EpiGlu E{WSP(WS_A + 48 * MiB), WSP(WS_ZS5), a->in[I_S5GLUB] + j * 512, WSP(WS_UH)}; pg8::gemm_phase(lds, g, S, E, tid);
 }
 __device__ __forceinline__ void ph_rwkv_p3(KArgs a0, LAS unsigned char* lds, int layer, int wave_s) { PH_PROLOG
-    for (int it = bx; it < rw::NSC * 8; it += G) rw::unit_pair<true>(a, j, it, lds, WSP(WS_PRW), WSP(WS_LORA), nullptr, (float*)(ws + WS_RWH), WSP(WS_A), WSP(WS_A + 48 * MiB), WSP(WS_ZS5), WSP(WS_UH), tid);
+    if (wave >= 4) __builtin_amdgcn_s_setprio(1);
+    for (int it = bx; it < rw::NSC * 8; it += G) rw::fix_unit(a, j, it, lds, WSP(WS_PRW), (const float*)(ws + WS_RWH), WSP(WS_A), WSP(WS_YB), WSP(WS_E), WSP(WS_E + 48 * MiB), (const float*)(ws + WS_BS), WSP(WS_UH), tid);
+    __builtin_amdgcn_s_setprio(0);
 }
 __device__ __forceinline__ void ph_outproj(KArgs a0, LAS unsigned char* lds, int layer, int wave_s, size_t mix_off) { PH_PROLOG
-    pg8::Gemm g{WSP(mix_off), WSP(WS_WOUT), DM, DM, DM}; pg8::StaticOrder S; S.init(T, DM, G, bx); pg8::EpiRes E{xb0, xb1, a->out}; pg8::gemm_phase(lds, g, S, E, tid);
+    pg8::Gemm g{WSP(mix_off), WSP((layer & 1) && G == 256 ? WS_WOUT2 : WS_WOUT), DM, DM, DM}; pg8::StaticOrder S; S.init(T, DM, G, bx); bf16_t* XO = (bf16_t*)a->out;
+    pg8::EpiRes E{layer == 0 ? a->in[I_XP] : (const float*)nullptr, a->in[I_XS], (layer & 1) ? WSP(WS_A) : XO, layer == 3 ? a->out : (float*)nullptr, (layer & 1) ? XO : WSP(WS_A), (float*)(ws + WS_SSQ)}; pg8::gemm_phase(lds, g, S, E, tid);
 }
 __device__ __forceinline__ void ph_odd_prep(KArgs a0, LAS unsigned char* lds, int layer, int wave_s) { PH_PROLOG
     LAS float* scr = (LAS float*)(lds + wave * 16384);
     const float* win = a->in[I_ODWIN] + (size_t)j * DM * OD_N; const float* wout = a->in[I_ODWOUT] + (size_t)j * DM * DM;
     constexpr int I1 = 16 * 80, I2 = 16 * 32;
+    if (G != 256)
     for (int it = gw; it < I1 + I2; it += NGW) { int r = it;
-        if (r < I1) { transpose_item(win, DM, OD_N, WSP(WS_WIN), scr, r, lane); continue; } r -= I1;
+        if (r < I1) { transpose_item(win, DM, OD_N, WSP(WS_WIN), scr, r, lane, a->in[I_ODNORM] + j * DM); continue; } r -= I1;
         transpose_item(wout, DM, DM, WSP(WS_WOUT), scr, r, lane); }
-    const float* gain = a->in[I_ODNORM] + j * DM; bf16_t* XN = WSP(WS_A);
-    for (int m = 2 * gw; m < T; m += 2 * NGW) rms_rows2_to_bf16(xb0 + (size_t)m * DM, xb0 + (size_t)(m + 1) * DM, gain, XN + (size_t)m * DM, XN + (size_t)(m + 1) * DM, lane);
+    rstd_from_ssq((const float*)(ws + WS_SSQ), (float*)(ws + WS_RSTD), bx * 512 + tid, G * 512);
 }
 __device__ __forceinline__ void ph_odd_inproj(KArgs a0, LAS unsigned char* lds, int layer, int wave_s) { PH_PROLOG
-    pg8::Gemm g{WSP(WS_A), WSP(WS_WIN), DM, DM, DM}; pg8::StaticOrder S; S.init(T, OD_N, G, bx); pg8::EpiBf16 E{WSP(WS_UH), OD_N}; pg8::gemm_phase(lds, g, S, E, tid);
+    pg8::Gemm g{WSP(WS_A), WSP(WS_WIN), DM, DM, DM}; pg8::StaticOrder S; S.init(T, OD_N, G, bx); pg8::EpiBf16S E; E.O = WSP(WS_UH); E.ldc = OD_N; E.rs = (const float*)(ws + WS_RSTD); pg8::gemm_phase(lds, g, S, E, tid);
+    if (layer == 1 && G == 256 && bx >= 128) s5_prep_group(a, 1, (bx - 128) >> 2, (bx - 128) & 3, lds, WSP(WS_BMAT), WSP(WS_W2), tid);
 }
 #ifdef PROBE_A
 __device__ __forceinline__ void ph_attn_probe(KArgs a0, LAS unsigned char* lds, int layer, int wave_s) { PH_PROLOG
     const float mref2 = attn_mref2(a, j);
-    for (int u = bx; u < (T / 128) * 4; u += G) attn_unit<PROBE_A>(a, j, u, lds, WSP(WS_UH), WSP(WS_A), tid, mref2);
+    for (int u = bx; u < (T / 128) * 4; u += G) attn_unit<PROBE_A>(a, j, u, lds, WSP(WS_UH), WSP(WS_MIXO), tid, mref2);
 }
 #endif
 __device__ __forceinline__ void ph_attn(KArgs a0, LAS unsigned char* lds, int layer, int wave_s) { PH_PROLOG
+    if (wave >= 4) __builtin_amdgcn_s_setprio(1);
     const float mref2 = attn_mref2(a, j);
-    for (int u = bx; u < (T / 128) * 4; u += G) attn_unit(a, j, u, lds, WSP(WS_UH), WSP(WS_A), tid, mref2);
+    for (int u = bx; u < (T / 128) * 4; u += G) attn_unit(a, j, u, lds, WSP(WS_UH), WSP(WS_MIXO), tid, mref2);
+    __builtin_amdgcn_s_setprio(0);
 }
 
 __global__ void __launch_bounds__(NWAVES * 64, 2) trunk_fwd(Args args) {
@@ -1072,7 +1220,7 @@
             RUN_PHASE(ph_odd_prep(a0, lds, layer, wave_s)); \
             RUN_PHASE(ph_odd_inproj(a0, lds, layer, wave_s)); \
             ATTN_PROBE(); RUN_PHASE(ph_attn(a0, lds, layer, wave_s)); \
-            RUN_PHASE(ph_outproj(a0, lds, layer, wave_s, WS_A)); } while (0)
+            RUN_PHASE(ph_outproj(a0, lds, layer, wave_s, WS_MIXO)); } while (0)
     EVEN_LAYER(0); ODD_LAYER(1); EVEN_LAYER(2); ODD_LAYER(3);
 #undef EVEN_LAYER
 #undef ODD_LAYER
```

New measurement: 3.721 ms, median of 2. 15.2% less time.
